# Kernel optimization log

Measured on AMD Instinct MI355X. Metric: run time of the kernel, lower is better.

## Reference

```python
"""Two-layer hybrid diffusion / flow-matching backbone over latent tokens with an un-noised context prefix.

Layer i uses token mixer (i mod 2): 0 = multi-head latent attention (low-rank compressed KV,
decoupled 2-D axial rotary key), 1 = bidirectional order-2 Hyena long convolution. Every layer is
followed by an expert-choice routed SwiGLU mixture of experts. Pre-RMSNorm with adaLN shift/scale/gate
from SiLU(c) (latent tokens) or SiLU(c_ctx) (context tokens), plain gated residual adds, final RMSNorm.

Inputs:  x (BATCH, SEQ, D_MODEL), c (BATCH, D_MODEL), ctx (BATCH, CTX_LEN, D_MODEL), c_ctx (D_MODEL,),
         plus per-layer parameters.
Output:  latent stream (BATCH, SEQ, D_MODEL).
"""
import math
import jax, jax.numpy as jnp
from jax import lax

D_MODEL = 2048
BATCH = 2
SEQ = 4096
DEPTH = 2

GRID_W = 64
CTX_LEN = 256
N_MIXERS = 2
N_MLA_LAYERS = (DEPTH + N_MIXERS - 1) // N_MIXERS
N_HYENA_LAYERS = DEPTH // N_MIXERS
NORM_EPS = 1e-6
MLA_HEADS = 16
MLA_Q_RANK = 512
MLA_KV_RANK = 256
MLA_NOPE_DIM = 128
MLA_ROPE_DIM = 64
MLA_V_DIM = 128
MLA_IN_DIM = MLA_Q_RANK + MLA_KV_RANK + MLA_ROPE_DIM
ROPE_THETA = 10000.0
Q_BLOCK = 128
HYENA_ORDER = 2
HYENA_SHORT = 3
HYENA_BANDS = 16
HYENA_EMB = 1 + 2 * HYENA_BANDS
HYENA_FILTER_WIDTH = 64
HYENA_TARGET = 1e-2
HYENA_FAST_PCT = 0.3
HYENA_SLOW_PCT = 1.5
N_EXPERTS = 16
EC_CAPACITY_FACTOR = 2
EXPERT_FF = 1024


F32 = jnp.float32


def rmsnorm(x, g):
    x32 = x.astype(F32)
    y = x32 * lax.rsqrt(jnp.mean(x32 * x32, axis=-1, keepdims=True) + NORM_EPS)
    return (y * g.astype(F32)).astype(x.dtype)


def ada_modulation(cvec, w, b):
    m = jax.nn.silu(cvec) @ w + b
    return m.reshape(cvec.shape[0], 6, D_MODEL)


def modulate(h, shift, scale):
    return h * (1 + scale[:, None, :]) + shift[:, None, :]


def axial_rope_tables(rows):
    row = jnp.broadcast_to(jnp.arange(rows)[:, None], (rows, GRID_W)).reshape(-1).astype(F32)
    col = jnp.broadcast_to(jnp.arange(GRID_W)[None, :], (rows, GRID_W)).reshape(-1).astype(F32)
    n_freq = MLA_ROPE_DIM // 4
    inv = ROPE_THETA ** (-jnp.arange(n_freq, dtype=F32) / n_freq)
    ang = jnp.concatenate([row[:, None] * inv, col[:, None] * inv], axis=-1)
    return jnp.cos(ang), jnp.sin(ang)


def apply_rope(x, cos, sin):
    half = MLA_ROPE_DIM // 2
    x32 = x.astype(F32)
    x1, x2 = x32[..., :half], x32[..., half:]
    out = jnp.concatenate([x1 * cos - x2 * sin, x2 * cos + x1 * sin], axis=-1)
    return out.astype(x.dtype)


def mla_latents(h, w_in, g_q, g_kv, w_uq, w_ukv, with_queries):
    B, L, _ = h.shape
    if with_queries:
        proj = h @ w_in
        cq, rest = proj[..., :MLA_Q_RANK], proj[..., MLA_Q_RANK:]
    else:
        rest = h @ w_in[:, MLA_Q_RANK:]
    ckv, k_rope = rest[..., :MLA_KV_RANK], rest[..., MLA_KV_RANK:]
    kv = (rmsnorm(ckv, g_kv) @ w_ukv).reshape(B, L, MLA_HEADS, MLA_NOPE_DIM + MLA_V_DIM)
    k_nope, v = kv[..., :MLA_NOPE_DIM], kv[..., MLA_NOPE_DIM:]
    if with_queries:
        q = (rmsnorm(cq, g_q) @ w_uq).reshape(B, L, MLA_HEADS, MLA_NOPE_DIM + MLA_ROPE_DIM)
        return k_nope, k_rope, v, q[..., :MLA_NOPE_DIM], q[..., MLA_NOPE_DIM:]
    return k_nope, k_rope, v


def block_attention(q_nope, q_rope, k_nope, k_rope, v):
    B, L = q_nope.shape[:2]
    nb = L // Q_BLOCK
    scale = (MLA_NOPE_DIM + MLA_ROPE_DIM) ** -0.5

    def split(t):
        return jnp.moveaxis(t.reshape((B, nb, Q_BLOCK) + t.shape[2:]), 1, 0)

    def one_block(args):
        qn, qr = args
        s = jnp.einsum('bqhd,bkhd->bhqk', qn, k_nope) + jnp.einsum('bqhr,bkr->bhqk', qr, k_rope)
        p = jax.nn.softmax(s.astype(F32) * scale, axis=-1).astype(v.dtype)
        return jnp.einsum('bhqk,bkhd->bqhd', p, v)

    o = lax.map(one_block, (split(q_nope), split(q_rope)))
    return jnp.moveaxis(o, 0, 1).reshape(B, L, MLA_HEADS * MLA_V_DIM)


def mla_mixer(h, h_c, rows, ctx_out, w_in, g_q, g_kv, w_uq, w_ukv, w_o):
    cos, sin = axial_rope_tables(rows)
    kn, kr, v, qn, qr = mla_latents(h, w_in, g_q, g_kv, w_uq, w_ukv, True)
    qr = apply_rope(qr, cos[:, None, :], sin[:, None, :])
    kr = apply_rope(kr, cos, sin)
    ctx_side = mla_latents(h_c, w_in, g_q, g_kv, w_uq, w_ukv, ctx_out)
    kn_c, kr_c, v_c = ctx_side[0], ctx_side[1], ctx_side[2]
    o = block_attention(qn, qr,
                        jnp.concatenate([kn, kn_c], axis=1),
                        jnp.concatenate([kr, kr_c], axis=1),
                        jnp.concatenate([v, v_c], axis=1))
    y = o @ w_o
    y_c = None
    if ctx_out:
        y_c = block_attention(ctx_side[3], ctx_side[4], kn_c, kr_c, v_c) @ w_o
    return y, y_c


def hyena_filters(L, w1, b1, w2, b2, w3, b3, freq):
    t = jnp.arange(L, dtype=F32) / L
    w = 2 * math.pi * jnp.arange(L, dtype=F32) / L
    bands = jnp.linspace(1e-4, HYENA_BANDS - 1, HYENA_BANDS, dtype=F32)
    ang = w[:, None] * bands[None, :]
    z = jnp.concatenate([t[:, None], jnp.cos(ang), -jnp.sin(ang)], axis=-1)
    fr = freq.astype(F32)
    a = jnp.sin(fr * (z @ w1.astype(F32) + b1.astype(F32)))
    a = jnp.sin(fr * (a @ w2.astype(F32) + b2.astype(F32)))
    hf = (a @ w3.astype(F32) + b3.astype(F32)).reshape(L, HYENA_ORDER, 2, D_MODEL)
    max_decay = math.log(HYENA_TARGET) / HYENA_FAST_PCT
    min_decay = math.log(HYENA_TARGET) / HYENA_SLOW_PCT
    deltas = jnp.linspace(min_decay, max_decay, D_MODEL, dtype=F32)
    hf = hf * jnp.exp(-t[:, None] * jnp.abs(deltas))[:, None, None, :]
    fwd = hf[:, :, 0]
    bwd = hf[1:, :, 1][::-1]
    k2 = jnp.concatenate([fwd, jnp.zeros((1, HYENA_ORDER, D_MODEL), F32), bwd], axis=0)
    k2 = k2 * lax.rsqrt(jnp.sum(k2 * k2, axis=0, keepdims=True) + NORM_EPS)
    return jnp.fft.rfft(k2, axis=0)


def short_conv(u, w, b):
    L = u.shape[1]
    up = jnp.pad(u, ((0, 0), (1, 1), (0, 0)))
    return up[:, :L] * w[0] + up[:, 1:L + 1] * w[1] + up[:, 2:] * w[2] + b


def long_conv(z, kf, skip):
    L = z.shape[1]
    z32 = z.astype(F32)
    zf = jnp.fft.rfft(z32, n=2 * L, axis=1)
    y = jnp.fft.irfft(zf * kf[None], n=2 * L, axis=1)[:, :L]
    return (y + skip.astype(F32) * z32).astype(z.dtype)


def hyena_mixer(h, w_in, conv_w, conv_b, f_w1, f_b1, f_w2, f_b2, f_w3, f_b3, f_freq, skip, w_out):
    L = h.shape[1]
    u = short_conv(h @ w_in, conv_w, conv_b)
    v, x1, x2 = u[..., :D_MODEL], u[..., D_MODEL:2 * D_MODEL], u[..., 2 * D_MODEL:]
    kf = hyena_filters(L, f_w1, f_b1, f_w2, f_b2, f_w3, f_b3, f_freq)
    z = x1 * long_conv(v, kf[:, 0], skip[0])
    z = x2 * long_conv(z, kf[:, 1], skip[1])
    return z @ w_out


def expert_choice_ffn(h, w_router, w_gate, w_up, w_down):
    B, T, D = h.shape
    cap = EC_CAPACITY_FACTOR * T // N_EXPERTS
    aff = jax.nn.softmax((h @ w_router).astype(F32), axis=-1)
    g, idx = lax.top_k(jnp.swapaxes(aff, 1, 2), cap)
    xg = jax.vmap(lambda hb, ib: hb[ib])(h, idx)
    a = jnp.einsum('becd,edf->becf', xg, w_gate)
    u = jnp.einsum('becd,edf->becf', xg, w_up)
    y = jnp.einsum('becf,efd->becd', jax.nn.silu(a) * u, w_down) * g[..., None].astype(h.dtype)
    return jax.vmap(lambda ib, yb: jnp.zeros((T, D), h.dtype).at[ib.reshape(-1)].add(yb.reshape(-1, D)))(idx, y)


def setup_inputs(seed: int = 0) -> dict:
    key = jax.random.key(seed)
    ks = jax.random.split(key, 32)
    D, E, F = D_MODEL, N_EXPERTS, EXPERT_FF
    nm, nh = N_MLA_LAYERS, N_HYENA_LAYERS

    def nrm(k, shape, scale):
        return jax.random.normal(k, shape, F32) * scale

    return {
        'x': nrm(ks[0], (BATCH, SEQ, D), 1.0),
        'c': nrm(ks[1], (BATCH, D), 1.0),
        'ctx': nrm(ks[2], (BATCH, CTX_LEN, D), 1.0),
        'c_ctx': nrm(ks[3], (D,), 1.0),
        'ada_w': nrm(ks[4], (DEPTH, D, 6 * D), 0.5 * D ** -0.5),
        'ada_b': nrm(ks[5], (DEPTH, 6 * D), 0.01),
        'norm_g': 1.0 + nrm(ks[6], (DEPTH, 2, D), 0.01),
        'final_g': 1.0 + nrm(ks[7], (D,), 0.01),
        'mla_w_in': nrm(ks[8], (nm, D, MLA_IN_DIM), D ** -0.5),
        'mla_g_q': 1.0 + nrm(ks[9], (nm, MLA_Q_RANK), 0.01),
        'mla_g_kv': 1.0 + nrm(ks[10], (nm, MLA_KV_RANK), 0.01),
        'mla_w_uq': nrm(ks[11], (nm, MLA_Q_RANK, MLA_HEADS * (MLA_NOPE_DIM + MLA_ROPE_DIM)), MLA_Q_RANK ** -0.5),
        'mla_w_ukv': nrm(ks[12], (nm, MLA_KV_RANK, MLA_HEADS * (MLA_NOPE_DIM + MLA_V_DIM)), MLA_KV_RANK ** -0.5),
        'mla_w_o': nrm(ks[13], (nm, MLA_HEADS * MLA_V_DIM, D), (MLA_HEADS * MLA_V_DIM) ** -0.5),
        'hy_w_in': nrm(ks[14], (nh, D, 3 * D), D ** -0.5),
        'hy_conv_w': nrm(ks[15], (nh, HYENA_SHORT, 3 * D), 0.6),
        'hy_conv_b': nrm(ks[16], (nh, 3 * D), 0.01),
        'hy_f_w1': nrm(ks[17], (nh, HYENA_EMB, HYENA_FILTER_WIDTH), HYENA_EMB ** -0.5),
        'hy_f_b1': nrm(ks[18], (nh, HYENA_FILTER_WIDTH), 0.1),
        'hy_f_w2': nrm(ks[19], (nh, HYENA_FILTER_WIDTH, HYENA_FILTER_WIDTH), HYENA_FILTER_WIDTH ** -0.5),
        'hy_f_b2': nrm(ks[20], (nh, HYENA_FILTER_WIDTH), 0.1),
        'hy_f_w3': nrm(ks[21], (nh, HYENA_FILTER_WIDTH, HYENA_ORDER * 2 * D), HYENA_FILTER_WIDTH ** -0.5),
        'hy_f_b3': nrm(ks[22], (nh, HYENA_ORDER * 2 * D), 0.01),
        'hy_f_freq': 1.0 + nrm(ks[23], (nh, HYENA_FILTER_WIDTH), 0.1),
        'hy_skip': nrm(ks[24], (nh, HYENA_ORDER, D), 0.5),
        'hy_w_out': nrm(ks[25], (nh, D, D), D ** -0.5),
        'moe_w_router': nrm(ks[26], (DEPTH, D, E), D ** -0.5),
        'moe_w_gate': nrm(ks[27], (DEPTH, E, D, F), D ** -0.5),
        'moe_w_up': nrm(ks[28], (DEPTH, E, D, F), D ** -0.5),
        'moe_w_down': nrm(ks[29], (DEPTH, E, F, D), F ** -0.5),
    }


def reference(x, c, ctx, c_ctx, ada_w, ada_b, norm_g, final_g,
              mla_w_in, mla_g_q, mla_g_kv, mla_w_uq, mla_w_ukv, mla_w_o,
              hy_w_in, hy_conv_w, hy_conv_b, hy_f_w1, hy_f_b1, hy_f_w2, hy_f_b2,
              hy_f_w3, hy_f_b3, hy_f_freq, hy_skip, hy_w_out,
              moe_w_router, moe_w_gate, moe_w_up, moe_w_down):
    ROWS = x.shape[1] // GRID_W
    for i in range(DEPTH):
        kind = i % N_MIXERS
        m = i // N_MIXERS
        ctx_out = any(j % N_MIXERS == 0 for j in range(i + 1, DEPTH))
        ctx_in = ctx_out or kind == 0
        mod = ada_modulation(c, ada_w[i], ada_b[i])
        h = modulate(rmsnorm(x, norm_g[i, 0]), mod[:, 0], mod[:, 1])
        h_c, mod_c = None, None
        if ctx_in:
            mod_c = ada_modulation(c_ctx[None], ada_w[i], ada_b[i])
            h_c = modulate(rmsnorm(ctx, norm_g[i, 0]), mod_c[:, 0], mod_c[:, 1])
        if kind == 0:
            y, y_c = mla_mixer(h, h_c, ROWS, ctx_out, mla_w_in[m], mla_g_q[m], mla_g_kv[m],
                               mla_w_uq[m], mla_w_ukv[m], mla_w_o[m])
        else:
            hp = (hy_w_in[m], hy_conv_w[m], hy_conv_b[m], hy_f_w1[m], hy_f_b1[m], hy_f_w2[m],
                  hy_f_b2[m], hy_f_w3[m], hy_f_b3[m], hy_f_freq[m], hy_skip[m], hy_w_out[m])
            y = hyena_mixer(h, *hp)
            y_c = hyena_mixer(h_c, *hp) if ctx_out else None
        x = x + mod[:, 2][:, None, :] * y
        hm = modulate(rmsnorm(x, norm_g[i, 1]), mod[:, 3], mod[:, 4])
        x = x + mod[:, 5][:, None, :] * expert_choice_ffn(hm, moe_w_router[i], moe_w_gate[i],
                                                          moe_w_up[i], moe_w_down[i])
        if ctx_out:
            ctx = ctx + mod_c[:, 2][:, None, :] * y_c
            hmc = modulate(rmsnorm(ctx, norm_g[i, 1]), mod_c[:, 3], mod_c[:, 4])
            ctx = ctx + mod_c[:, 5][:, None, :] * expert_choice_ffn(hmc, moe_w_router[i], moe_w_gate[i],
                                                                    moe_w_up[i], moe_w_down[i])
    return rmsnorm(x, final_g)
```

## Files before the change

### kernel.hip

```cpp
#include <hip/hip_runtime.h>
#include <cstdio>
#include <cstdint>
namespace pg8 {
#define PG8_LAS __attribute__((address_space(3)))
typedef unsigned short bf16_t;
typedef short bf16x8 __attribute__((ext_vector_type(8)));
typedef float f32x4 __attribute__((ext_vector_type(4)));
typedef unsigned u32x4 __attribute__((ext_vector_type(4)));
constexpr int BM = 256, BK = 64, HALF = 128, HTB = HALF * BK * 2  , STAGE_BYTES = 8 * HTB, NXCD = 8, WGM = 8;

__host__ __device__ __forceinline__ int lds_byte(int r, int c) { const int st = (r >> 4) * 2 + (c >> 5), rr = r & 15, cc = c & 31, ob = rr * 64 + cc * 2; return st * 1024 + (ob ^ (((ob >> 9) & 1) << 5)); }
__host__ __device__ __forceinline__ void stage_rc(int b, int& R, int& C) { const int st = b / 1024, sb = b % 1024, swz = sb ^ (((sb >> 9) & 1) << 5); R = (st >> 1) * 16 + swz / 64; C = (st & 1) * 32 + (swz % 64) / 2; }
__host__ __device__ __forceinline__ int perm32(int rho) { const int n = rho >> 4, i = rho & 15; return 8 * (i >> 2) + 4 * n + (i & 3); }

struct Unit { int pm, pn; };
struct Gemm { const bf16_t* A; const bf16_t* Bt; int M, N, K; };

struct StaticOrder {
    int nM, nN, nwg, G, c;
    __host__ __device__ void init(int M, int N, int G_, int c_) { nM = M / BM; nN = N / BM; nwg = nM * nN; G = G_; c = c_; }
    __host__ __device__ bool next(int i, Unit& u) const {
        const long L = (long)i * G + c; if (L >= nwg) return false;
        int wgid = (int)L; { const int q = nwg / NXCD, r = nwg % NXCD, xcd = wgid % NXCD, off = wgid / NXCD; wgid = (xcd < r ? xcd * (q + 1) : r * (q + 1) + (xcd - r) * q) + off; }
        const int nig = WGM * nN, gid = wgid / nig, fm = gid * WGM, gsz = (nM - fm) < WGM ? (nM - fm) : WGM;
        u.pm = fm + ((wgid % nig) % gsz); u.pn = (wgid % nig) / gsz; return true;
    }
    __device__ __forceinline__ void a_ready(const Unit&) const {}
    __device__ __forceinline__ void done(const Unit&) const {}
};

__device__ __forceinline__ unsigned cvt_pk_bf16(float lo, float hi) { unsigned r; asm volatile("v_cvt_pk_bf16_f32 %0, %1, %2" : "=v"(r) : "v"(lo), "v"(hi)); return r; }
typedef float f32x2 __attribute__((ext_vector_type(2)));
struct EpiF32Plain {
    static constexpr bool PERM = false, AFTER_DRAIN = false;
    float* C; int ldc;
    __device__ __forceinline__ void operator()(const f32x4 (&acc)[2][2][4][2], const Unit& u, int wr, int wc, int fr, int fq) const {
        const int row0 = u.pm * BM + wr * 64 + fr, col0 = u.pn * BM + wc * 32 + 4 * fq;
#pragma unroll
        for (int ai = 0; ai < 2; ++ai)
#pragma unroll
            for (int m = 0; m < 4; ++m) { float* rowp = C + (size_t)(row0 + ai * HALF + m * 16) * ldc + col0;
#pragma unroll
                for (int bj = 0; bj < 2; ++bj)
#pragma unroll
                    for (int n = 0; n < 2; ++n) *(f32x4*)(rowp + bj * HALF + n * 16) = acc[ai][bj][m][n]; }
    }
};
struct EpiBf16Plain {
    static constexpr bool PERM = true, AFTER_DRAIN = false;
    bf16_t* O; int ldc; int pn_mask;
    __device__ __forceinline__ void operator()(const f32x4 (&acc)[2][2][4][2], const Unit& u, int wr, int wc, int fr, int fq) const {
        const int row0 = u.pm * BM + wr * 64 + fr, col0 = (u.pn & pn_mask) * BM + wc * 32 + 8 * fq;
#pragma unroll
        for (int ai = 0; ai < 2; ++ai)
#pragma unroll
            for (int m = 0; m < 4; ++m) { bf16_t* rowp = O + (size_t)(row0 + ai * HALF + m * 16) * ldc + col0;
#pragma unroll
                for (int bj = 0; bj < 2; ++bj) { const f32x4 v0 = acc[ai][bj][m][0], v1 = acc[ai][bj][m][1];
                    u32x4 w; w.x = cvt_pk_bf16(v0[0], v0[1]); w.y = cvt_pk_bf16(v0[2], v0[3]); w.z = cvt_pk_bf16(v1[0], v1[1]); w.w = cvt_pk_bf16(v1[2], v1[3]);
                    *(u32x4*)(rowp + bj * HALF) = w; } }
    }
};
struct EpiQRope {
    static constexpr bool PERM = true, AFTER_DRAIN = false;
    bf16_t* O; const float* cs;
    __device__ __forceinline__ void operator()(const f32x4 (&acc)[2][2][4][2], const Unit& u, int wr, int wc, int fr, int fq) const {
        const int row0 = u.pm * BM + wr * 64 + fr;
#pragma unroll
        for (int ai = 0; ai < 2; ++ai)
#pragma unroll
            for (int m = 0; m < 4; ++m) { const int row = row0 + ai * HALF + m * 16; const int bb = row >= 4352 ? 1 : 0; const int l = row - bb * 4352; const bool lat = l < 4096; const int lp = lat ? l : 0;
#pragma unroll
                for (int bj = 0; bj < 2; ++bj) { const int c0 = u.pn * BM + bj * HALF + wc * 32 + 8 * fq; const int hh = c0 / 192, jj = c0 - hh * 192;
                    f32x4 v0 = acc[ai][bj][m][0], v1 = acc[ai][bj][m][1];
                    if (jj >= 128 && lat) { const f32x4* cp = (const f32x4*)(cs + ((size_t)lp * 32 + ((jj - 128) >> 1)) * 2); const f32x4 ca = cp[0], cb = cp[1];
                        const f32x4 a = v0, b = v1;
                        v0[0] = a[0] * ca[0] - a[1] * ca[1]; v0[1] = a[1] * ca[0] + a[0] * ca[1]; v0[2] = a[2] * ca[2] - a[3] * ca[3]; v0[3] = a[3] * ca[2] + a[2] * ca[3];
                        v1[0] = b[0] * cb[0] - b[1] * cb[1]; v1[1] = b[1] * cb[0] + b[0] * cb[1]; v1[2] = b[2] * cb[2] - b[3] * cb[3]; v1[3] = b[3] * cb[2] + b[2] * cb[3]; }
                    u32x4 w; w.x = cvt_pk_bf16(v0[0], v0[1]); w.y = cvt_pk_bf16(v0[2], v0[3]); w.z = cvt_pk_bf16(v1[0], v1[1]); w.w = cvt_pk_bf16(v1[2], v1[3]);
                    *(u32x4*)(O + (size_t)row * 3072 + c0) = w; } }
    }
};
struct EpiResid {
    static constexpr bool PERM = false, AFTER_DRAIN = false;
    const float* base; float* out; const float* gate; int gstride;
    __device__ __forceinline__ void operator()(const f32x4 (&acc)[2][2][4][2], const Unit& u, int wr, int wc, int fr, int fq) const {
        const int row0 = u.pm * BM + wr * 64 + fr, col0 = u.pn * BM + wc * 32 + 4 * fq; const float* gp = gate + (size_t)(u.pm >> 4) * gstride + col0;
        f32x4 gv[2][2];
#pragma unroll
        for (int bj = 0; bj < 2; ++bj)
#pragma unroll
            for (int n = 0; n < 2; ++n) gv[bj][n] = *(const f32x4*)(gp + bj * HALF + n * 16);
#pragma unroll
        for (int ai = 0; ai < 2; ++ai)
#pragma unroll
            for (int m = 0; m < 4; ++m) { const size_t off = (size_t)(row0 + ai * HALF + m * 16) * 2048 + col0;
#pragma unroll
                for (int bj = 0; bj < 2; ++bj)
#pragma unroll
                    for (int n = 0; n < 2; ++n) { const f32x4 bs = *(const f32x4*)(base + off + bj * HALF + n * 16); *(f32x4*)(out + off + bj * HALF + n * 16) = bs + gv[bj][n] * acc[ai][bj][m][n]; }
                asm volatile("" ::: "memory"); }
    }
};
struct EpiSwiGLU {
    static constexpr bool PERM = true, AFTER_DRAIN = false;
    bf16_t* O;
    __device__ __forceinline__ float silu(float g) const { return g * __builtin_amdgcn_rcpf(1.0f + __builtin_amdgcn_exp2f(-1.4426950408889634f * g)); }
    __device__ __forceinline__ void operator()(const f32x4 (&acc)[2][2][4][2], const Unit& u, int wr, int wc, int fr, int fq) const {
        const int row0 = u.pm * BM + wr * 64 + fr, col0 = (u.pn & 7) * 128 + wc * 32 + 8 * fq;
#pragma unroll
        for (int ai = 0; ai < 2; ++ai)
#pragma unroll
            for (int m = 0; m < 4; ++m) { const f32x4 g0 = acc[ai][0][m][0], g1 = acc[ai][0][m][1], u0 = acc[ai][1][m][0], u1 = acc[ai][1][m][1];
                u32x4 w; w.x = cvt_pk_bf16(silu(g0[0]) * u0[0], silu(g0[1]) * u0[1]); w.y = cvt_pk_bf16(silu(g0[2]) * u0[2], silu(g0[3]) * u0[3]);
                w.z = cvt_pk_bf16(silu(g1[0]) * u1[0], silu(g1[1]) * u1[1]); w.w = cvt_pk_bf16(silu(g1[2]) * u1[2], silu(g1[3]) * u1[3]);
                *(u32x4*)(O + (size_t)(row0 + ai * HALF + m * 16) * 1024 + col0) = w; }
    }
};
struct MoeOrder {
    int G, c;
    __device__ __forceinline__ bool next(int i, Unit& u) const {
        int e, j;
        if (G == 256) { if (i >= 2) return false; e = i * 8 + (c & 7); j = c >> 3; }
        else { const int L = i * G + c; if (L >= 512) return false; e = L >> 5; j = L & 31; }
        u.pm = e * 4 + (j & 3); u.pn = e * 8 + (j >> 2); return true;
    }
    __device__ __forceinline__ void a_ready(const Unit&) const {}
    __device__ __forceinline__ void done(const Unit&) const {}
};

template <class Epi, class Sched, bool ALIGN_EPI = false, bool SP2 = false>
__device__ __forceinline__ void gemm_phase(PG8_LAS unsigned char* lds, const Gemm g, const Sched& S, const Epi& E) {
    const int tid = threadIdx.x, wid = __builtin_amdgcn_readfirstlane(tid >> 6), lane = tid & 63, wr = wid >> 2, wc = wid & 3, fr = lane & 15, fq = lane >> 4;
    const int K = g.K, nt = K / BK;
    unsigned voffA[2], voffB[2];
#pragma unroll
    for (int i = 0; i < 2; ++i) { int R, C; stage_rc(tid * 16 + i * 8192, R, C); const int Rb = Epi::PERM ? ((R & ~31) + perm32(R & 31)) : R;
        voffA[i] = (unsigned)(R * K + C) * 2u; voffB[i] = (unsigned)(Rb * K + C) * 2u; }
    const size_t kstep = (size_t)(BK * 2);
    const size_t hstep = (size_t)HALF * K * 2;
    const size_t tstep = 2 * hstep;
    const unsigned ldsw = (unsigned)wid * 1024u;
    const int aoff = lds_byte(wr * 64 + fr, fq * 8), boff = lds_byte(wc * 32 + fr, fq * 8);
#define PG8_SA(b, h) (((b) * 2 + (h)) * HTB)
#define PG8_SB(b, h) ((4 + (b) * 2 + (h)) * HTB)
#define PG8_STAGE(bufoff, gbase, voff) do { _Pragma("unroll") for (int _i = 0; _i < 2; ++_i) \
        __builtin_amdgcn_global_load_lds((const unsigned*)((const char*)(gbase) + (voff)[_i]), (PG8_LAS unsigned*)(lds + (bufoff) + ldsw + _i * 8192), 16, 0, 0); } while (0)
#define PG8_LDA(dst, b, h) do { _Pragma("unroll") for (int m = 0; m < 4; ++m) _Pragma("unroll") for (int k = 0; k < 2; ++k) dst[m][k] = *(const PG8_LAS bf16x8*)(lds + PG8_SA(b, h) + aoff + m * 2048 + k * 1024); } while (0)
#define PG8_LDB(dst, b, h) do { _Pragma("unroll") for (int n = 0; n < 2; ++n) _Pragma("unroll") for (int k = 0; k < 2; ++k) dst[n][k] = *(const PG8_LAS bf16x8*)(lds + PG8_SB(b, h) + boff + n * 2048 + k * 1024); } while (0)
#define PG8_MMA(ai, bj, At, Bt) do { __builtin_amdgcn_s_setprio(1); _Pragma("unroll") for (int m = 0; m < 4; ++m) _Pragma("unroll") for (int n = 0; n < 2; ++n) _Pragma("unroll") for (int k = 0; k < 2; ++k) \
        acc[ai][bj][m][n] = __builtin_amdgcn_mfma_f32_16x16x32_bf16(Bt[n][k], At[m][k], acc[ai][bj][m][n], 0, 0, 0); __builtin_amdgcn_s_setprio(0); } while (0)
#define PG8_WAIT_V(n) asm volatile("s_waitcnt vmcnt(" #n ")" ::: "memory")
#define PG8_WAIT_L(n) asm volatile("s_waitcnt lgkmcnt(" #n ")" ::: "memory")
#define PG8_BAR __builtin_amdgcn_s_barrier()
#define PG8_SCHED __builtin_amdgcn_sched_barrier(0)
    Unit cur, nxt; int ui = 0;
    if (!S.next(0, cur)) return;
    f32x4 acc[2][2][4][2];
#pragma unroll
    for (int a = 0; a < 2; ++a)
#pragma unroll
        for (int b = 0; b < 2; ++b)
#pragma unroll
            for (int m = 0; m < 4; ++m)
#pragma unroll
                for (int n = 0; n < 2; ++n) acc[a][b][m][n] = (f32x4){0.f, 0.f, 0.f, 0.f};
    bf16x8 At[4][2], B0[2][2], B1[2][2];
    const char* cA = (const char*)g.A + (size_t)cur.pm * tstep; const char* cB = (const char*)g.Bt + (size_t)cur.pn * tstep;
    S.a_ready(cur);
    if constexpr (SP2) {
        PG8_STAGE(PG8_SB(0, 0), cB, voffB); PG8_STAGE(PG8_SB(0, 1), cB + hstep, voffB); PG8_STAGE(PG8_SA(0, 0), cA, voffA); PG8_STAGE(PG8_SA(0, 1), cA + hstep, voffA);
        if (wr == 1) PG8_BAR;
        PG8_WAIT_V(2); PG8_BAR;
        PG8_STAGE(PG8_SB(1, 0), cB + kstep, voffB); PG8_STAGE(PG8_SA(1, 0), cA + kstep, voffA); PG8_STAGE(PG8_SB(1, 1), cB + hstep + kstep, voffB);
        PG8_WAIT_V(6); PG8_BAR;
    } else {
        PG8_STAGE(PG8_SB(0, 0), cB, voffB); PG8_STAGE(PG8_SA(0, 0), cA, voffA); PG8_STAGE(PG8_SB(0, 1), cB + hstep, voffB); PG8_STAGE(PG8_SA(0, 1), cA + hstep, voffA);
        if (wr == 1) PG8_BAR;
        PG8_WAIT_V(4); PG8_BAR;
        PG8_STAGE(PG8_SB(1, 0), cB + kstep, voffB); PG8_STAGE(PG8_SA(1, 0), cA + kstep, voffA); PG8_STAGE(PG8_SB(1, 1), cB + hstep + kstep, voffB);
        PG8_WAIT_V(6); PG8_BAR;
    }
    for (;;) {
        const bool has_next = S.next(ui + 1, nxt);
        const char* nA = has_next ? (const char*)g.A + (size_t)nxt.pm * tstep : cA; const char* nB = has_next ? (const char*)g.Bt + (size_t)nxt.pn * tstep : cB;
        for (int t = 0; t < nt; t += 2) {
            const bool last = (t == nt - 2);
            const char* a1 = cA + (size_t)(t + 1) * kstep;
            const char* a2 = last ? nA : cA + (size_t)(t + 2) * kstep; const char* b2 = last ? nB : cB + (size_t)(t + 2) * kstep;
            const char* a3 = a2 + kstep; const char* b3 = b2 + kstep;
            if (last && has_next) S.a_ready(nxt);
            if constexpr (SP2) {
            PG8_LDB(B0, 0, 0); PG8_LDB(B1, 0, 1); PG8_SCHED; PG8_LDA(At, 0, 0); PG8_STAGE(PG8_SA(1, 1), a1 + hstep, voffA);
            PG8_WAIT_V(8); PG8_WAIT_L(0); PG8_BAR; PG8_MMA(0, 0, At, B0); PG8_MMA(0, 1, At, B1); PG8_BAR; PG8_SCHED;
            PG8_LDA(At, 0, 1); PG8_STAGE(PG8_SB(0, 0), b2, voffB); PG8_STAGE(PG8_SB(0, 1), b2 + hstep, voffB); PG8_STAGE(PG8_SA(0, 0), a2, voffA);
            PG8_WAIT_V(8); PG8_WAIT_L(0); PG8_BAR; PG8_MMA(1, 0, At, B0); PG8_MMA(1, 1, At, B1); PG8_BAR; PG8_SCHED;
            PG8_LDB(B0, 1, 0); PG8_LDB(B1, 1, 1); PG8_SCHED; PG8_LDA(At, 1, 0); PG8_STAGE(PG8_SA(0, 1), a2 + hstep, voffA);
            PG8_WAIT_V(8); PG8_WAIT_L(0); PG8_BAR; PG8_MMA(0, 0, At, B0); PG8_MMA(0, 1, At, B1); PG8_BAR; PG8_SCHED;
            PG8_LDA(At, 1, 1); PG8_STAGE(PG8_SB(1, 0), b3, voffB); PG8_STAGE(PG8_SB(1, 1), b3 + hstep, voffB); PG8_STAGE(PG8_SA(1, 0), a3, voffA);
            PG8_WAIT_V(8); PG8_WAIT_L(0); PG8_BAR; PG8_MMA(1, 0, At, B0); PG8_MMA(1, 1, At, B1); PG8_BAR; PG8_SCHED;
            } else {
            PG8_LDB(B0, 0, 0); PG8_SCHED; PG8_LDA(At, 0, 0); PG8_STAGE(PG8_SA(1, 1), a1 + hstep, voffA);
            PG8_WAIT_L(8); PG8_BAR; PG8_WAIT_L(0); PG8_MMA(0, 0, At, B0); PG8_BAR; PG8_SCHED;
            PG8_LDB(B1, 0, 1); PG8_STAGE(PG8_SB(0, 0), b2, voffB);
            PG8_BAR; PG8_WAIT_L(0); PG8_MMA(0, 1, At, B1); PG8_BAR;
            PG8_LDA(At, 0, 1); PG8_STAGE(PG8_SA(0, 0), a2, voffA);
            PG8_BAR; PG8_WAIT_L(0); PG8_MMA(1, 0, At, B0); PG8_BAR; PG8_SCHED;
            PG8_STAGE(PG8_SB(0, 1), b2 + hstep, voffB);
            PG8_WAIT_V(6); PG8_BAR; PG8_MMA(1, 1, At, B1); PG8_BAR;
            PG8_LDB(B0, 1, 0); PG8_SCHED; PG8_LDA(At, 1, 0); PG8_STAGE(PG8_SA(0, 1), a2 + hstep, voffA);
            PG8_WAIT_L(8); PG8_BAR; PG8_WAIT_L(0); PG8_MMA(0, 0, At, B0); PG8_BAR; PG8_SCHED;
            PG8_LDB(B1, 1, 1); PG8_STAGE(PG8_SB(1, 0), b3, voffB);
            PG8_BAR; PG8_WAIT_L(0); PG8_MMA(0, 1, At, B1); PG8_BAR;
            PG8_LDA(At, 1, 1); PG8_STAGE(PG8_SA(1, 0), a3, voffA);
            PG8_BAR; PG8_WAIT_L(0); PG8_MMA(1, 0, At, B0); PG8_BAR; PG8_SCHED;
            PG8_STAGE(PG8_SB(1, 1), b3 + hstep, voffB);
            PG8_WAIT_V(6); PG8_BAR; PG8_MMA(1, 1, At, B1); PG8_BAR;
            }
        }
        if constexpr (ALIGN_EPI) { if (wr == 0) PG8_BAR; }
        if constexpr (!Epi::AFTER_DRAIN) { E(acc, cur, wr, wc, fr, fq); S.done(cur); }
        if (!has_next) break;
#pragma unroll
        for (int a = 0; a < 2; ++a)
#pragma unroll
            for (int b = 0; b < 2; ++b)
#pragma unroll
                for (int m = 0; m < 4; ++m)
#pragma unroll
                    for (int n = 0; n < 2; ++n) acc[a][b][m][n] = (f32x4){0.f, 0.f, 0.f, 0.f};
        cur = nxt; cA = nA; cB = nB; ++ui;
        if constexpr (ALIGN_EPI) { if (wr == 1) PG8_BAR; }
    }
    PG8_WAIT_V(0);
    if constexpr (!ALIGN_EPI) { if (wr == 0) PG8_BAR; }
    PG8_BAR;
    if constexpr (Epi::AFTER_DRAIN) { E.fused(acc, cur, wr, wc, fr, fq, lds, wid, lane); S.done(cur); }
#undef PG8_SA
#undef PG8_SB
#undef PG8_STAGE
#undef PG8_LDA
#undef PG8_LDB
#undef PG8_MMA
#undef PG8_WAIT_V
#undef PG8_WAIT_L
#undef PG8_BAR
#undef PG8_SCHED
}
}
#define GAS __attribute__((address_space(1)))
#define LAS __attribute__((address_space(3)))
typedef unsigned short bf16;
typedef unsigned v4u __attribute__((ext_vector_type(4)));
typedef unsigned v2u __attribute__((ext_vector_type(2)));
typedef float f32x4 __attribute__((ext_vector_type(4)));
typedef float f32x2 __attribute__((ext_vector_type(2)));
typedef float f32x16 __attribute__((ext_vector_type(16)));
typedef short bf16x8 __attribute__((ext_vector_type(8)));
typedef short s16x4 __attribute__((ext_vector_type(4)));
typedef GAS unsigned gu32;
#define RLX_AGENT __ATOMIC_RELAXED, __HIP_MEMORY_SCOPE_AGENT
#define LDS_WAIT() asm volatile("s_waitcnt lgkmcnt(0)" ::: "memory")
#define VM_WAIT() asm volatile("s_waitcnt vmcnt(0)" ::: "memory")
__device__ __forceinline__ unsigned pk2(float lo, float hi) { unsigned r; asm volatile("v_cvt_pk_bf16_f32 %0, %1, %2" : "=v"(r) : "v"(lo), "v"(hi)); return r; }
__device__ __forceinline__ float bf_lo(unsigned w) { return __uint_as_float(w << 16); }
__device__ __forceinline__ float bf_hi(unsigned w) { return __uint_as_float(w & 0xffff0000u); }
__device__ __forceinline__ float bf1(bf16 h) { return __uint_as_float(((unsigned)h) << 16); }
__device__ __forceinline__ float wave_sum(float v) {
#pragma unroll
    for (int o = 1; o < 64; o <<= 1) v += __shfl_xor(v, o);
    return v;
}
__device__ __forceinline__ int wave_sum_i(int v) {
#pragma unroll
    for (int o = 1; o < 64; o <<= 1) v += __shfl_xor(v, o);
    return v;
}

#define XB_TMO      128
#define XB_XCNT(j)  (256  + 64 * (j))
#define XB_XSUB(j)  (1280 + 64 * (j))
#define XB_XGEN(j)  (2304 + 64 * (j))
#define XB_TOP      3328
#define XB_TOPGEN   3392
#define XCD_BAR_WORDS 3456
#define XB_SPIN_CAP (1u << 18)

__device__ __forceinline__ unsigned xb_ld(unsigned* p)              { return __hip_atomic_load(p, __ATOMIC_RELAXED, __HIP_MEMORY_SCOPE_AGENT); }
__device__ __forceinline__ unsigned xb_add(unsigned* p, unsigned v) { return __hip_atomic_fetch_add(p, v, __ATOMIC_RELAXED, __HIP_MEMORY_SCOPE_AGENT); }
__device__ __forceinline__ unsigned xb_xcc_id() { return (unsigned)__builtin_amdgcn_s_getreg((3 << 11) | 20) & 0xFu; }
#define XB_SPIN(cond, bar) do { unsigned _sp = 0; while (cond) { __builtin_amdgcn_s_sleep(1); \
    if ((++_sp & 255u) == 0u) { if (xb_ld(&(bar)[XB_TMO])) break; if (_sp > XB_SPIN_CAP) { atomicAdd(&(bar)[XB_TMO], 1u); break; } } } } while (0)

struct XcdBarrier {
    unsigned* bar; unsigned x;
    volatile LAS unsigned* st;
};

__device__ __forceinline__ XcdBarrier xcd_barrier_post(unsigned* bar, volatile LAS unsigned* st) {
    XcdBarrier b; b.bar = bar; b.x = xb_xcc_id(); b.st = st;
    if (threadIdx.x == 0) (void)xb_add(&bar[XB_XCNT(b.x)], 1u);
    return b;
}
__device__ __forceinline__ void xcd_barrier_complete(unsigned* bar, unsigned x, unsigned& nloc, unsigned& nx) {
    const unsigned G = gridDim.x * gridDim.y * gridDim.z;
    unsigned sum, cnt, mine, sp = 0u;
    for (;;) {
        sum = 0u; cnt = 0u; mine = 0u;
#pragma unroll
        for (unsigned j = 0; j < 16; ++j) { const unsigned c = xb_ld(&bar[XB_XCNT(j)]); sum += c; cnt += (c > 0u) ? 1u : 0u; mine = (j == x) ? c : mine; }
        if (sum == G) break;
        __builtin_amdgcn_s_sleep(1);
        if ((++sp & 255u) == 0u) { if (xb_ld(&bar[XB_TMO])) break; if (sp > XB_SPIN_CAP) { atomicAdd(&bar[XB_TMO], 1u); break; } }
    }
    nloc = mine > 0u ? mine : 1u; nx = cnt > 0u ? cnt : 1u;
}

__device__ __forceinline__ void xcd_barrier(const XcdBarrier& b) {
    asm volatile("s_waitcnt vmcnt(0)" ::: "memory");
    __syncthreads();
    if (threadIdx.x == 0) {
        unsigned* bar = b.bar;
        __builtin_amdgcn_s_waitcnt(0);
        unsigned nloc = b.st[0], nx = b.st[1];
        if (nloc == 0u) { xcd_barrier_complete(bar, b.x, nloc, nx); b.st[0] = nloc; b.st[1] = nx; }
        const unsigned old = xb_add(&bar[XB_XSUB(b.x)], 1u);
        const unsigned gen = old / nloc;
        if (old + 1u == (gen + 1u) * nloc) {
            __builtin_amdgcn_fence(__ATOMIC_RELEASE, "agent");
            asm volatile("s_waitcnt vmcnt(0)" ::: "memory");
            const unsigned og = xb_add(&bar[XB_TOP], 1u);
            const unsigned tg = og / nx;
            if (og + 1u == (tg + 1u) * nx) xb_add(&bar[XB_TOPGEN], 1u);
            else XB_SPIN(xb_ld(&bar[XB_TOPGEN]) == tg, bar);
            __builtin_amdgcn_fence(__ATOMIC_ACQUIRE, "agent");
            xb_add(&bar[XB_XGEN(b.x)], 1u);
            asm volatile("s_waitcnt vmcnt(0)" ::: "memory");
        } else {
            XB_SPIN(xb_ld(&bar[XB_XGEN(b.x)]) == gen, bar);
            __builtin_amdgcn_fence(__ATOMIC_ACQUIRE, "agent");
            asm volatile("s_waitcnt vmcnt(0)" ::: "memory");
        }
    }
    __syncthreads();
}

constexpr int NWAVES = 8;
constexpr int DM = 2048, NB = 2, SEQ = 4096, CTXL = 256, LT = SEQ + CTXL  , MT = NB * LT  , MX = NB * SEQ  ;
constexpr int NH = 16, QRANK = 512, KVRANK = 256, INDIM = 832, INPAD = 1024, QW = NH * 192  , KVW = NH * 256  ;
constexpr int NE = 16, CAP = 512, FFD = 1024, MROWS = NB * NE * CAP  ;
constexpr float EPS = 1e-6f;
constexpr size_t MiB = 1u << 20;
constexpr size_t WS_CTL = 0, CTL_ZERO_BYTES = 1 * MiB;
constexpr size_t WS_MOD = 64 * 1024;
constexpr size_t WS_CS = 1 * MiB, WS_A2T = 2 * MiB, WS_A2R = 3 * MiB, WS_TW = 4 * MiB  , WS_AFF = 5 * MiB  , WS_TOK = 5 * MiB + 512 * 1024  ;
constexpr size_t WS_WIN = 8 * MiB, WS_WUQ = 12 * MiB, WS_WUKV = 15 * MiB, WS_WO = 17 * MiB, WS_HYWOUT = 25 * MiB, WS_HYWIN = 33 * MiB;
constexpr size_t WS_WGU = 64 * MiB  , WS_WD = 320 * MiB  ;
constexpr size_t WS_H = 448 * MiB  , WS_PROJ = 482 * MiB  , WS_CQN = 516 * MiB, WS_CKVN = 525 * MiB, WS_KROPE = 530 * MiB;
constexpr size_t WS_Q = 532 * MiB, WS_KV = 583 * MiB, WS_O = 651 * MiB, WS_X1 = 683 * MiB  , WS_XG = 747 * MiB, WS_ACT = 811 * MiB, WS_Y = 843 * MiB, WS_END = 907 * MiB;
constexpr size_t WS_U = 532 * MiB  , WS_ZT = 628 * MiB  , WS_Z = 482 * MiB  ;
constexpr int CW_TMO = 0, CW_BAR = 4096;
constexpr int LDS_BYTES = 155648, MISC_OFF = 153600;
constexpr int NPHASE = 21;

struct Frame {
    LAS unsigned char* lds; unsigned char* ldsg;
    int tid, lane, wave, vcu, G;
    float* out; unsigned char* ws;
};
__device__ __forceinline__ const float* arg_in(int i) {
    const __attribute__((address_space(4))) unsigned long long* ka = (const __attribute__((address_space(4))) unsigned long long*)__builtin_amdgcn_kernarg_segment_ptr();
    asm volatile("" : "+s"(ka));
    return (const float*)(const __attribute__((address_space(1))) float*)ka[i];
}
#define WSP(T, off) ((T*)(F.ws + (off)))

__device__ __forceinline__ int uq_srccol(int n) { const int hh = n / 192, jj = n - hh * 192; if (jj < 128) return n; const int r = jj - 128; return hh * 192 + 128 + (r >> 1) + 32 * (r & 1); }
template <bool VEC>
__device__ __forceinline__ void transpose_item(const float* src, int N, int c0, int k0, bf16* dst, int K, LAS float* scr, int lane) {
    if constexpr (VEC) {
        const float* s = src + (size_t)k0 * N + c0 + (lane & 15) * 4;
        f32x4 v[16];
#pragma unroll
        for (int i = 0; i < 16; ++i) v[i] = *(const f32x4*)(s + (size_t)(4 * i + (lane >> 4)) * N);
#pragma unroll
        for (int i = 0; i < 16; ++i) { LAS float* d = scr + (4 * i + (lane >> 4)) * 65 + (lane & 15) * 4; d[0] = v[i][0]; d[1] = v[i][1]; d[2] = v[i][2]; d[3] = v[i][3]; }
    } else {
        const int sc = uq_srccol(c0 + lane);
        const float* s = src + (size_t)k0 * N + sc;
#pragma unroll 16
        for (int kk = 0; kk < 64; ++kk) scr[kk * 65 + lane] = s[(size_t)kk * N];
    }
    LDS_WAIT(); asm volatile("" ::: "memory");
    const int c = lane & 7;
#pragma unroll
    for (int jj = 0; jj < 8; ++jj) { const int n = (lane >> 3) + 8 * jj; const LAS float* s = scr + (8 * c) * 65 + n;
        v4u o; o.x = pk2(s[0 * 65], s[1 * 65]); o.y = pk2(s[2 * 65], s[3 * 65]); o.z = pk2(s[4 * 65], s[5 * 65]); o.w = pk2(s[6 * 65], s[7 * 65]);
        *(v4u*)(dst + (size_t)n * K + k0 + 8 * c) = o; }
    LDS_WAIT(); asm volatile("" ::: "memory");
}
__device__ __forceinline__ float silu_f(float x) { return x / (1.0f + __expf(-x)); }

__device__ __forceinline__ void p0_prologue(Frame& F) {
    const int gw = F.vcu * NWAVES + F.wave, NGW = F.G * NWAVES;
#ifndef NO_PA
    {
        LAS float* scr = (LAS float*)(F.lds + F.wave * 16640);
        constexpr int I0 = 32 * 13, I1 = 8 * 48, I2 = 4 * 64, I3 = 32 * 32, I4 = 32 * 32, I5 = 32 * 96, I6 = 32 * 1024, I7 = 32 * 512;
        constexpr int NITEMS = I0 + I1 + I2 + I3 + I4 + I5 + I6 + I7;
#pragma unroll 1
        for (int it = gw; it < NITEMS; it += NGW) {
            int r = it; const float* src; int N, c0, k0, K; bf16* dst; bool vec = true;
            if (r < I0) { const int kb = r / 13, nb = r % 13; src = arg_in(8); N = INDIM; c0 = nb * 64; k0 = kb * 64; K = DM; dst = WSP(bf16, WS_WIN) + (size_t)nb * 64 * DM; }
            else if ((r -= I0) < I1) { const int kb = r / 48, nb = r % 48; src = arg_in(11); N = QW; c0 = nb * 64; k0 = kb * 64; K = QRANK; dst = WSP(bf16, WS_WUQ) + (size_t)nb * 64 * QRANK; vec = false; }
            else if ((r -= I1) < I2) { const int kb = r / 64, nb = r % 64; src = arg_in(12); N = KVW; c0 = nb * 64; k0 = kb * 64; K = KVRANK; dst = WSP(bf16, WS_WUKV) + (size_t)nb * 64 * KVRANK; }
            else if ((r -= I2) < I3) { const int kb = r / 32, nb = r % 32; src = arg_in(13); N = DM; c0 = nb * 64; k0 = kb * 64; K = DM; dst = WSP(bf16, WS_WO) + (size_t)nb * 64 * DM; }
            else if ((r -= I3) < I4) { const int kb = r / 32, nb = r % 32; src = arg_in(25); N = DM; c0 = nb * 64; k0 = kb * 64; K = DM; dst = WSP(bf16, WS_HYWOUT) + (size_t)nb * 64 * DM; }
            else if ((r -= I4) < I5) { const int kb = r / 96, nb = r % 96; src = arg_in(14); N = 3 * DM; c0 = nb * 64; k0 = kb * 64; K = DM; dst = WSP(bf16, WS_HYWIN) + (size_t)nb * 64 * DM; }
            else if ((r -= I5) < I6) { const int le = r >> 10, q = r & 1023, kb = q >> 5, nb = q & 31;
                src = (((nb >> 1) & 1) ? arg_in(28) : arg_in(27)) + (size_t)le * DM * FFD; N = FFD; c0 = (nb >> 2) * 128 + (nb & 1) * 64; k0 = kb * 64; K = DM; dst = WSP(bf16, WS_WGU) + ((size_t)le * 2048 + nb * 64) * DM; }
            else { r -= I6; const int le = r >> 9, q = r & 511, kb = q >> 5, nb = q & 31;
                src = arg_in(29) + (size_t)le * FFD * DM; N = DM; c0 = nb * 64; k0 = kb * 64; K = FFD; dst = WSP(bf16, WS_WD) + ((size_t)le * 2048 + nb * 64) * FFD; }
            if (vec) transpose_item<true>(src, N, c0, k0, dst, K, scr, F.lane); else transpose_item<false>(src, N, c0, k0, dst, K, scr, F.lane);
        }
    }
#endif
    __syncthreads();
#ifndef NO_PB
    {
        LAS float* sv = (LAS float*)F.lds;
        LAS float* part = sv + 3 * DM;
        { const float* cin = arg_in(1); const float* cctx = arg_in(3);
        for (int i = F.tid; i < 3 * DM; i += 512) { const float cv = i < 2 * DM ? cin[i] : cctx[i - 2 * DM]; sv[i] = silu_f(cv); } }
        __syncthreads();
        float* mod = WSP(float, WS_MOD); const float* adaw = arg_in(4); const float* adab = arg_in(5);
        const int q = F.tid % 24, kg = F.tid / 24;
        for (int un = F.vcu; un < 256; un += F.G) {
            const int layer = un >> 7, n0 = (un & 127) * 96;
            const float* W = adaw + (size_t)layer * DM * 6 * DM + n0 + q * 4;
            f32x4 a0 = {0.f, 0.f, 0.f, 0.f}, a1 = a0, a2 = a0;
            if (kg < 21) {
#pragma unroll 8
                for (int k = kg; k < DM; k += 21) { const f32x4 w = *(const f32x4*)(W + (size_t)k * (6 * DM)); a0 += sv[k] * w; a1 += sv[DM + k] * w; a2 += sv[2 * DM + k] * w; }
                LAS float* pp = part + kg * 288 + q * 4;
                *(LAS f32x4*)pp = a0; *(LAS f32x4*)(pp + 96) = a1; *(LAS f32x4*)(pp + 192) = a2;
            }
            __syncthreads();
            if (F.tid < 288) { const int m = F.tid / 96, nn = F.tid % 96; float s = adab[(size_t)layer * 6 * DM + n0 + nn];
#pragma unroll
                for (int g = 0; g < 21; ++g) s += part[g * 288 + F.tid];
                mod[((size_t)layer * 3 + m) * 6 * DM + n0 + nn] = s; }
            __syncthreads();
        }
    }
#endif
    __syncthreads();
#ifndef NO_PC
    {
        LAS float* h1s = (LAS float*)F.lds;
        const float* w1 = arg_in(17); const float* b1 = arg_in(18); const float* w2 = arg_in(19); const float* b2 = arg_in(20); const float* fr = arg_in(23);
        float* a2T = WSP(float, WS_A2T); float* a2R = WSP(float, WS_A2R);
        const int lp = F.tid >> 6, j = F.tid & 63;
        for (int un = F.vcu; un < SEQ / 8; un += F.G) {
            const int l = un * 8 + lp;
            const float t = (float)l / (float)SEQ, w = 6.283185307179586f * (float)l / (float)SEQ;
            float pre = b1[j] + t * w1[j];
#pragma unroll
            for (int i = 0; i < 16; ++i) { const float band = 1e-4f + (float)i * ((15.0f - 1e-4f) / 15.0f); const float ang = w * band;
                pre += cosf(ang) * w1[(1 + i) * 64 + j] - sinf(ang) * w1[(17 + i) * 64 + j]; }
            const float f = fr[j];
            __syncthreads();
            h1s[lp * 64 + j] = sinf(f * pre);
            __syncthreads();
            float p2 = b2[j];
#pragma unroll 8
            for (int i = 0; i < 64; ++i) p2 += h1s[lp * 64 + i] * w2[i * 64 + j];
            const float a = sinf(f * p2);
            a2T[(size_t)j * SEQ + l] = a;
            if (l >= 1) a2R[(size_t)j * SEQ + (SEQ - l)] = a; else a2R[(size_t)j * SEQ] = 0.f;
        }
    }
#endif
#ifndef NO_PD
    {
        f32x2* cs = WSP(f32x2, WS_CS);
        for (int i = F.vcu * 512 + F.tid; i < SEQ * 32; i += F.G * 512) { const int l = i >> 5, q = i & 31; const float pos = (float)((q < 16) ? (l >> 6) : (l & 63));
            const float inv = powf(10000.0f, -(float)(q & 15) / 16.0f); const float ang = pos * inv; cs[i] = (f32x2){cosf(ang), sinf(ang)}; }
        f32x2* tw = WSP(f32x2, WS_TW);
        for (int i = F.vcu * 512 + F.tid; i < 8192; i += F.G * 512) { float s, c; if (i < 4096) sincospif((float)i / 2048.0f, &s, &c); else sincospif((float)(i - 4096) / 4096.0f, &s, &c); tw[i] = (f32x2){c, -s}; }
    }
#endif
}

__device__ __forceinline__ void norm_store(const f32x4 (&v)[8], float rstd, const float* g, const float* shift, const float* scale, bf16* orow, int lane) {
#pragma unroll
    for (int j = 0; j < 8; ++j) { const int c = 4 * (64 * j + lane); const f32x4 g4 = *(const f32x4*)(g + c), sh = *(const f32x4*)(shift + c), sc = *(const f32x4*)(scale + c);
        const f32x4 y = v[j] * rstd * g4 * (1.0f + sc) + sh; v2u o; o.x = pk2(y[0], y[1]); o.y = pk2(y[2], y[3]); *(v2u*)(orow + c) = o; }
}
__device__ __forceinline__ void p1_norm0(Frame& F) {
    const int gw = F.vcu * NWAVES + F.wave, NGW = F.G * NWAVES;
    const float* mod = WSP(float, WS_MOD); bf16* H = WSP(bf16, WS_H); const float* xin = arg_in(0); const float* cin = arg_in(2); const float* ng = arg_in(6);
    for (int row = gw; row < MT; row += NGW) {
        const int b = row >= LT ? 1 : 0, r = row - b * LT; const bool lat = r < SEQ;
        const float* xr = lat ? xin + ((size_t)b * SEQ + r) * DM : cin + ((size_t)b * CTXL + (r - SEQ)) * DM;
        const float* mr = mod + (size_t)(lat ? b : 2) * 6 * DM;
        f32x4 v[8]; float s = 0.f;
#pragma unroll
        for (int j = 0; j < 8; ++j) { v[j] = *(const f32x4*)(xr + 4 * (64 * j + F.lane)); s += (v[j][0] * v[j][0] + v[j][1] * v[j][1]) + (v[j][2] * v[j][2] + v[j][3] * v[j][3]); }
        const float rstd = 1.0f / sqrtf(wave_sum(s) * (1.0f / DM) + EPS);
        norm_store(v, rstd, ng, mr, mr + DM, H + (size_t)row * DM, F.lane);
    }
}
__device__ __forceinline__ void p3_latent(Frame& F) {
    const int gw = F.vcu * NWAVES + F.wave, NGW = F.G * NWAVES;
    const float* proj = WSP(float, WS_PROJ); bf16* cqn = WSP(bf16, WS_CQN); bf16* ckvn = WSP(bf16, WS_CKVN); bf16* kro = WSP(bf16, WS_KROPE); const f32x2* cs = WSP(f32x2, WS_CS);
    const float* gq = arg_in(9); const float* gkv = arg_in(10);
    for (int row = gw; row < MT; row += NGW) {
        const float* pr = proj + (size_t)row * INPAD; const int l = row % LT;
        const f32x4 q0 = *(const f32x4*)(pr + 4 * F.lane), q1 = *(const f32x4*)(pr + 256 + 4 * F.lane), kv = *(const f32x4*)(pr + 512 + 4 * F.lane);
        float sq = (q0[0] * q0[0] + q0[1] * q0[1]) + (q0[2] * q0[2] + q0[3] * q0[3]) + (q1[0] * q1[0] + q1[1] * q1[1]) + (q1[2] * q1[2] + q1[3] * q1[3]);
        float sk = (kv[0] * kv[0] + kv[1] * kv[1]) + (kv[2] * kv[2] + kv[3] * kv[3]);
        const float rq = 1.0f / sqrtf(wave_sum(sq) * (1.0f / QRANK) + EPS), rk = 1.0f / sqrtf(wave_sum(sk) * (1.0f / KVRANK) + EPS);
        { const f32x4 g0 = *(const f32x4*)(gq + 4 * F.lane), g1 = *(const f32x4*)(gq + 256 + 4 * F.lane), g2 = *(const f32x4*)(gkv + 4 * F.lane);
          const f32x4 y0 = q0 * rq * g0, y1 = q1 * rq * g1, y2 = kv * rk * g2;
          v2u o; o.x = pk2(y0[0], y0[1]); o.y = pk2(y0[2], y0[3]); *(v2u*)(cqn + (size_t)row * QRANK + 4 * F.lane) = o;
          o.x = pk2(y1[0], y1[1]); o.y = pk2(y1[2], y1[3]); *(v2u*)(cqn + (size_t)row * QRANK + 256 + 4 * F.lane) = o;
          o.x = pk2(y2[0], y2[1]); o.y = pk2(y2[2], y2[3]); *(v2u*)(ckvn + (size_t)row * KVRANK + 4 * F.lane) = o; }
        if (F.lane < 32) { const float x1 = pr[768 + F.lane], x2 = pr[800 + F.lane]; float o1 = x1, o2 = x2;
            if (l < SEQ) { const f32x2 c = cs[(size_t)l * 32 + F.lane]; o1 = x1 * c.x - x2 * c.y; o2 = x2 * c.x + x1 * c.y; }
            ((unsigned*)(kro + (size_t)row * 64))[F.lane] = pk2(o1, o2); }
    }
}
__device__ __forceinline__ void p8_norm_router(Frame& F, int layer) {
    const int gw = F.vcu * NWAVES + F.wave, NGW = F.G * NWAVES;
    const float* X = WSP(float, WS_X1); bf16* H = WSP(bf16, WS_H); float* aff = WSP(float, WS_AFF);
    const float* mod = WSP(float, WS_MOD) + (size_t)layer * 3 * 6 * DM; const float* g = arg_in(6) + (size_t)(layer * 2 + 1) * DM;
    LAS float* wr = (LAS float*)F.lds;
    __syncthreads();
    { const float* W = arg_in(26) + (size_t)layer * DM * NE;
      for (int i = F.tid; i < DM * NE / 4; i += 512) { const int c = i >> 2, q = i & 3; *(LAS f32x4*)(wr + c * 16 + (c >> 2) * 4 + q * 4) = *(const f32x4*)(W + (size_t)i * 4); } }
    __syncthreads();
    for (int row = gw; row < MX; row += NGW) {
        const int b = row >> 12, t = row & 4095; const float* xr = X + (size_t)row * DM; const float* shift = mod + (size_t)b * 6 * DM + 3 * DM; const float* scale = shift + DM;
        f32x4 v[8]; float s = 0.f;
#pragma unroll
        for (int j = 0; j < 8; ++j) { v[j] = *(const f32x4*)(xr + 4 * (64 * j + F.lane)); s += (v[j][0] * v[j][0] + v[j][1] * v[j][1]) + (v[j][2] * v[j][2] + v[j][3] * v[j][3]); }
        const float rstd = 1.0f / sqrtf(wave_sum(s) * (1.0f / DM) + EPS);
        f32x4 lg[4] = {{0.f, 0.f, 0.f, 0.f}, {0.f, 0.f, 0.f, 0.f}, {0.f, 0.f, 0.f, 0.f}, {0.f, 0.f, 0.f, 0.f}};
#pragma unroll
        for (int j = 0; j < 8; ++j) { const int c = 4 * (64 * j + F.lane); const f32x4 g4 = *(const f32x4*)(g + c), sh = *(const f32x4*)(shift + c), sc = *(const f32x4*)(scale + c);
            const f32x4 y = v[j] * rstd * g4 * (1.0f + sc) + sh; v2u o; o.x = pk2(y[0], y[1]); o.y = pk2(y[2], y[3]); *(v2u*)(H + (size_t)row * DM + c) = o;
            const LAS float* wp = wr + c * 16 + (c >> 2) * 4;
#pragma unroll
            for (int q = 0; q < 4; ++q) {
#pragma unroll
                for (int e4 = 0; e4 < 4; ++e4) lg[e4] += y[q] * *(const LAS f32x4*)(wp + q * 16 + e4 * 4); } }
        float lv[16];
#pragma unroll
        for (int e = 0; e < 16; ++e) lv[e] = wave_sum(lg[e >> 2][e & 3]);
        float mx = lv[0];
#pragma unroll
        for (int e = 1; e < 16; ++e) mx = fmaxf(mx, lv[e]);
        float den = 0.f;
#pragma unroll
        for (int e = 0; e < 16; ++e) { lv[e] = __expf(lv[e] - mx); den += lv[e]; }
        float mine = 0.f;
#pragma unroll
        for (int e = 0; e < 16; ++e) mine = (F.lane == e) ? lv[e] : mine;
        if (F.lane < 16) aff[((size_t)b * NE + F.lane) * SEQ + t] = mine / den;
    }
    __syncthreads();
}
__device__ __forceinline__ void p9_select_gather(Frame& F) {
    const float* aff = WSP(float, WS_AFF); int* tok = WSP(int, WS_TOK); const bf16* H = WSP(bf16, WS_H); bf16* XG = WSP(bf16, WS_XG);
    LAS int* red = (LAS int*)F.lds;
    LAS int* sel = (LAS int*)(F.lds + 256);
    for (int un = F.vcu; un < NB * NE * 8; un += F.G) {
        const int be = un >> 3, part = un & 7, b = be >> 4, e = be & 15;
        const float* ar = aff + (size_t)be * SEQ + 8 * F.tid;
        const f32x4 a0 = *(const f32x4*)ar, a1 = *(const f32x4*)(ar + 4);
        unsigned key[8] = {__float_as_uint(a0[0]), __float_as_uint(a0[1]), __float_as_uint(a0[2]), __float_as_uint(a0[3]), __float_as_uint(a1[0]), __float_as_uint(a1[1]), __float_as_uint(a1[2]), __float_as_uint(a1[3])};
        __syncthreads();
        unsigned prefix = 0u;
        for (int bit = 30; bit >= 0; --bit) {
            const unsigned cand = prefix | (1u << bit); int c = 0;
#pragma unroll
            for (int i = 0; i < 8; ++i) c += (key[i] >= cand) ? 1 : 0;
            c = wave_sum_i(c);
            LAS int* slot = red + (bit & 1) * 8;
            if (F.lane == 0) slot[F.wave] = c;
            __syncthreads();
            int tot = 0;
#pragma unroll
            for (int w = 0; w < 8; ++w) tot += slot[w];
            if (tot >= CAP) prefix = cand;
        }
        int cgt = 0, ceq = 0;
#pragma unroll
        for (int i = 0; i < 8; ++i) { cgt += (key[i] > prefix) ? 1 : 0; ceq += (key[i] == prefix) ? 1 : 0; }
        int pk = (ceq << 16) | cgt, inc = pk;
#pragma unroll
        for (int o = 1; o < 64; o <<= 1) { const int y = __shfl_up(inc, o); if (F.lane >= o) inc += y; }
        __syncthreads();
        if (F.lane == 63) red[16 + F.wave] = inc;
        __syncthreads();
        int wpre = 0, total = 0;
#pragma unroll
        for (int w = 0; w < 8; ++w) { const int x = red[16 + w]; if (w < F.wave) wpre += x; total += x; }
        const int exc = wpre + inc - pk;
        const int need = CAP - (total & 0xffff);
        int eqb = exc >> 16, gtb = exc & 0xffff;
        int slotv[8];
#pragma unroll
        for (int i = 0; i < 8; ++i) { const bool gt = key[i] > prefix, eq = key[i] == prefix; const bool s = gt || (eq && eqb < need);
            const int before = gtb + (eqb < need ? eqb : need);
            slotv[i] = s ? before : -1; gtb += gt ? 1 : 0; eqb += eq ? 1 : 0; }
#pragma unroll
        for (int i = 0; i < 8; ++i) if (slotv[i] >= 0) sel[slotv[i]] = 8 * F.tid + i;
        if (part == 0) { int* tr = tok + (size_t)be * SEQ + 8 * F.tid; *(int4*)tr = make_int4(slotv[0], slotv[1], slotv[2], slotv[3]); *(int4*)(tr + 4) = make_int4(slotv[4], slotv[5], slotv[6], slotv[7]); }
        __syncthreads();
#pragma unroll
        for (int i = 0; i < 8; ++i) { const int sl = part * 64 + F.wave * 8 + i; const int t = sel[sl];
            const v4u* src = (const v4u*)(H + ((size_t)b * SEQ + t) * DM) + F.lane; v4u* dst = (v4u*)(XG + ((size_t)e * 1024 + b * CAP + sl) * DM) + F.lane;
            const v4u r0 = src[0], r1 = src[64], r2 = src[128], r3 = src[192]; dst[0] = r0; dst[64] = r1; dst[128] = r2; dst[192] = r3; }
        __syncthreads();
    }
}
template <bool FINAL>
__device__ __forceinline__ void p12_combine_norm(Frame& F, int layer) {
    const int gw = F.vcu * NWAVES + F.wave, NGW = F.G * NWAVES;
    float* X = WSP(float, WS_X1); bf16* H = WSP(bf16, WS_H); const float* aff = WSP(float, WS_AFF); const int* tok = WSP(int, WS_TOK); const bf16* Y = WSP(bf16, WS_Y);
    const float* modl = WSP(float, WS_MOD) + (size_t)layer * 3 * 6 * DM; const float* gfin = FINAL ? arg_in(7) : arg_in(6) + (size_t)((layer + 1) * 2) * DM;
    for (int row = gw; row < MX; row += NGW) {
        const int b = row >> 12, t = row & 4095; float* xr = X + (size_t)row * DM; const float* g5 = modl + (size_t)b * 6 * DM + 5 * DM;
        f32x4 v[8], acc[8];
#pragma unroll
        for (int j = 0; j < 8; ++j) { v[j] = *(const f32x4*)(xr + 4 * (64 * j + F.lane)); acc[j] = (f32x4){0.f, 0.f, 0.f, 0.f}; }
        int sv = -1; float av = 0.f;
        if (F.lane < 16) { sv = tok[((size_t)b * NE + F.lane) * SEQ + t]; av = aff[((size_t)b * NE + F.lane) * SEQ + t]; }
#pragma unroll
        for (int e = 0; e < 16; ++e) { const int s = __builtin_amdgcn_readlane(sv, e); const float a = __builtin_bit_cast(float, __builtin_amdgcn_readlane(__builtin_bit_cast(int, av), e));
            if (s >= 0) { const bf16* yr = Y + ((size_t)e * 1024 + b * CAP + s) * DM;
#pragma unroll
                for (int j = 0; j < 8; ++j) { const v2u w = *(const v2u*)(yr + 4 * (64 * j + F.lane)); acc[j] += a * (f32x4){bf_lo(w.x), bf_hi(w.x), bf_lo(w.y), bf_hi(w.y)}; } } }
        float s2 = 0.f;
#pragma unroll
        for (int j = 0; j < 8; ++j) { const f32x4 g4 = *(const f32x4*)(g5 + 4 * (64 * j + F.lane)); v[j] += g4 * acc[j]; s2 += (v[j][0] * v[j][0] + v[j][1] * v[j][1]) + (v[j][2] * v[j][2] + v[j][3] * v[j][3]); }
        const float rstd = 1.0f / sqrtf(wave_sum(s2) * (1.0f / DM) + EPS);
        if constexpr (FINAL) {
#pragma unroll
            for (int j = 0; j < 8; ++j) { const int c = 4 * (64 * j + F.lane); *(f32x4*)(F.out + (size_t)row * DM + c) = v[j] * rstd * *(const f32x4*)(gfin + c); }
        } else {
#pragma unroll
            for (int j = 0; j < 8; ++j) *(f32x4*)(xr + 4 * (64 * j + F.lane)) = v[j];
            const float* m1 = WSP(float, WS_MOD) + (size_t)(layer + 1) * 3 * 6 * DM + (size_t)b * 6 * DM;
            norm_store(v, rstd, gfin, m1, m1 + DM, H + (size_t)row * DM, F.lane);
        }
    }
}
__device__ __forceinline__ void p15_transpose(Frame& F) {
    const int gw = F.vcu * NWAVES + F.wave, NGW = F.G * NWAVES;
    const bf16* ZT = WSP(bf16, WS_ZT); bf16* Z = WSP(bf16, WS_Z);
    LAS bf16* scr = (LAS bf16*)(F.lds + F.wave * 8704);
    for (int tl = gw; tl < (DM / 64) * (MX / 64); tl += NGW) {
        const int dt = tl & 31, tt = tl >> 5;
#pragma unroll
        for (int i = 0; i < 8; ++i) { const int d = 8 * i + (F.lane >> 3); const v4u w = *(const v4u*)(ZT + (size_t)(dt * 64 + d) * MX + tt * 64 + (F.lane & 7) * 8);
            LAS bf16* p = scr + d * 68 + (F.lane & 7) * 8; *(LAS v2u*)p = (v2u){w.x, w.y}; *(LAS v2u*)(p + 4) = (v2u){w.z, w.w}; }
        LDS_WAIT(); asm volatile("" ::: "memory");
#pragma unroll
        for (int i = 0; i < 8; ++i) { const int tk = 8 * i + (F.lane >> 3), d0 = (F.lane & 7) * 8; unsigned short h[8];
#pragma unroll
            for (int q = 0; q < 8; ++q) h[q] = scr[(d0 + q) * 68 + tk];
            v4u o; o.x = h[0] | ((unsigned)h[1] << 16); o.y = h[2] | ((unsigned)h[3] << 16); o.z = h[4] | ((unsigned)h[5] << 16); o.w = h[6] | ((unsigned)h[7] << 16);
            *(v4u*)(Z + (size_t)(tt * 64 + tk) * DM + dt * 64 + d0) = o; }
        LDS_WAIT(); asm volatile("" ::: "memory");
    }
}

namespace att {
constexpr int NW = 8, QBLK = 32, KVBLK = 64, KROW = 384  ;
constexpr float SCALE = 0.07216878364870322f;
constexpr float THR = 8.f;
#ifndef ATT_SDEPTH
#define ATT_SDEPTH 1
#endif
constexpr int SDEPTH = ATT_SDEPTH;
constexpr int SHM_V = KVBLK * 128 * 2, SHM_K = KVBLK * KROW, SHM_QR = 2 * SHM_V + 2 * SHM_K + NW * 64 * 4  , SHM_ATTN = SHM_QR + NW * 4096;
#define KSWZ(row, colB) ((row) * 384 + ((colB) ^ (((row) & 7) << 4)))
#define SBAR() __builtin_amdgcn_sched_barrier(0)
__device__ __forceinline__ int crow(int r, int hi) { return (r & 3) + 8 * (r >> 2) + 4 * hi; }
__device__ __forceinline__ void partialSM(f32x16& p0, f32x16& p1, float& m_reg, float& mn, float& alpha) {
  constexpr float C = SCALE * 1.4426950408889634f;
  float pmax = p0[0];
#pragma unroll
  for (int r = 1; r < 16; ++r) pmax = fmaxf(pmax, p0[r]);
#pragma unroll
  for (int r = 0; r < 16; ++r) pmax = fmaxf(pmax, p1[r]);
  { auto rr = __builtin_amdgcn_permlane32_swap(__float_as_uint(pmax), __float_as_uint(pmax), false, false);
    pmax = fmaxf(__uint_as_float(rr[0]), __uint_as_float(rr[1])); }
  if (__builtin_expect(__all(pmax - m_reg <= THR / SCALE), 1)) { mn = m_reg; alpha = 1.f; }
  else { mn = fmaxf(m_reg, pmax); alpha = __builtin_amdgcn_exp2f((m_reg - mn) * C); m_reg = mn; }
  const float mnC = -mn * C;
#pragma unroll
  for (int r = 0; r < 16; ++r) p0[r] = fmaf(p0[r], C, mnC);
#pragma unroll
  for (int r = 0; r < 16; ++r) p1[r] = fmaf(p1[r], C, mnC);
#pragma unroll
  for (int r = 0; r < 16; ++r) p0[r] = __builtin_amdgcn_exp2f(p0[r]);
}
__device__ __forceinline__ void finishSM(f32x16& p0, f32x16& p1, float alpha, float& l_reg, bf16x8& pa0, bf16x8& pa1, bf16x8& pa2, bf16x8& pa3) {
#pragma unroll
  for (int r = 0; r < 16; ++r) p1[r] = __builtin_amdgcn_exp2f(p1[r]);
  float ps = 0;
#pragma unroll
  for (int r = 0; r < 16; ++r) ps += p0[r];
#pragma unroll
  for (int r = 0; r < 16; ++r) ps += p1[r];
  { auto rr = __builtin_amdgcn_permlane32_swap(__float_as_uint(ps), __float_as_uint(ps), false, false);
    ps = __uint_as_float(rr[0]) + __uint_as_float(rr[1]); }
  l_reg = l_reg * alpha + ps;
#define PK4(P, BASE, OUT) do { unsigned a0 = pk2(P[BASE + 0], P[BASE + 1]), a1 = pk2(P[BASE + 2], P[BASE + 3]);   \
    unsigned b0 = pk2(P[BASE + 4], P[BASE + 5]), b1 = pk2(P[BASE + 6], P[BASE + 7]);                              \
    auto r0 = __builtin_amdgcn_permlane32_swap(a0, b0, false, false); auto r1 = __builtin_amdgcn_permlane32_swap(a1, b1, false, false); \
    v4u w = {r0[0], r1[0], r0[1], r1[1]}; OUT = *reinterpret_cast<bf16x8*>(&w); } while (0)
  PK4(p0, 0, pa0); PK4(p0, 8, pa1); PK4(p1, 0, pa2); PK4(p1, 8, pa3);
#undef PK4
}
__device__ __forceinline__ void qkt(f32x16& p0, f32x16& p1, const char* Ks, const bf16x8* qr, const char* qL, const int (&kb)[4]) {
  p0 = f32x16{}; p1 = f32x16{};
#pragma unroll
  for (int d0 = 0; d0 < 12; ++d0) {
    const bf16x8 qf = d0 < 8 ? qr[d0 < 8 ? d0 : 0] : *reinterpret_cast<const bf16x8*>(qL + (d0 - 8) * 1024);
    const bf16x8 b0 = *reinterpret_cast<const bf16x8*>(Ks + kb[d0 & 3] + (d0 >> 2) * 128);
    const bf16x8 b1 = *reinterpret_cast<const bf16x8*>(Ks + kb[d0 & 3] + (d0 >> 2) * 128 + 32 * 384);
    p0 = __builtin_amdgcn_mfma_f32_32x32x16_bf16(b0, qf, p0, 0, 0, 0);
    p1 = __builtin_amdgcn_mfma_f32_32x32x16_bf16(b1, qf, p1, 0, 0, 0); }
}
__device__ __forceinline__ int v_st(int k, int c) { const int kk = (k & ~0xC) | ((k & 4) << 1) | ((k & 8) >> 1); return ((kk >> 3) * 4 + (c >> 5)) * 512 + ((kk & 7) * 32 + (c & 31)) * 2; }
__device__ __forceinline__ int v_rd_base(int lane) { return ((lane & 3) << 3) | (((lane >> 2) & 3) << 6) | (((lane >> 4) & 1) << 5) | (((lane >> 5) & 1) << 8); }
constexpr int v_rd_off(int d0, int ks, int half) { return d0 * 512 + ks * 4096 + half * 2048; }
template <int OFF> __device__ __forceinline__ s16x4 tr_read(int vb) {
  s16x4 r; asm volatile("ds_read_b64_tr_b16 %0, %1 offset:%2" : "=&v"(r) : "v"(vb), "i"(OFF) : "memory"); return r;
}
template <int D0> __device__ __forceinline__ void pv_one(f32x16& od, int vb, bf16x8 pa0, bf16x8 pa1, bf16x8 pa2, bf16x8 pa3) {
  const s16x4 l0 = tr_read<v_rd_off(D0, 0, 0)>(vb), h0 = tr_read<v_rd_off(D0, 0, 1)>(vb), l1 = tr_read<v_rd_off(D0, 1, 0)>(vb), h1 = tr_read<v_rd_off(D0, 1, 1)>(vb);
  const s16x4 l2 = tr_read<v_rd_off(D0, 2, 0)>(vb), h2 = tr_read<v_rd_off(D0, 2, 1)>(vb), l3 = tr_read<v_rd_off(D0, 3, 0)>(vb), h3 = tr_read<v_rd_off(D0, 3, 1)>(vb);
  asm volatile("s_waitcnt lgkmcnt(0)" ::: "memory"); SBAR();
#define PKV(L, H) (bf16x8){L[0], L[1], L[2], L[3], H[0], H[1], H[2], H[3]}
  od = __builtin_amdgcn_mfma_f32_32x32x16_bf16(pa0, PKV(l0, h0), od, 0, 0, 0);
  od = __builtin_amdgcn_mfma_f32_32x32x16_bf16(pa1, PKV(l1, h1), od, 0, 0, 0);
  od = __builtin_amdgcn_mfma_f32_32x32x16_bf16(pa2, PKV(l2, h2), od, 0, 0, 0);
  od = __builtin_amdgcn_mfma_f32_32x32x16_bf16(pa3, PKV(l3, h3), od, 0, 0, 0);
#undef PKV
}
__device__ __forceinline__ void pv_d0(f32x16* o, int vb, bf16x8 pa0, bf16x8 pa1, bf16x8 pa2, bf16x8 pa3) {
  pv_one<0>(o[0], vb, pa0, pa1, pa2, pa3); pv_one<1>(o[1], vb, pa0, pa1, pa2, pa3); pv_one<2>(o[2], vb, pa0, pa1, pa2, pa3); pv_one<3>(o[3], vb, pa0, pa1, pa2, pa3);
}
__device__ __forceinline__ void attn_body(const bf16* __restrict__ Qb, const bf16* __restrict__ Kn, const bf16* __restrict__ Kr, const bf16* __restrict__ Vh, bf16* __restrict__ Ob, int seq, char* lds) {
  constexpr int LDQ = 3072, LDK = 4096, LDR = 64, LDO = 2048;
  const int tid = threadIdx.x, wid = tid >> 6, lane = tid & 63, r32 = lane & 31, hi = lane >> 5;
  char* V_lds = lds; char* K_lds = lds + 2 * SHM_V;
  float* ws = (float*)(lds + 2 * SHM_V + 2 * SHM_K) + wid * 64; float* li_l = ws; float* al_l = ws + 32;
  float m_reg = -1e30f, l_reg = 0; f32x16 o[4] = {}; bf16x8 qr[8];
  char* qL = lds + SHM_QR + wid * 4096 + lane * 16;
  const bf16* Qw = Qb + (unsigned)((wid * QBLK + r32) * LDQ + hi * 8);
#pragma unroll
  for (int d0 = 0; d0 < 8; ++d0) qr[d0] = *reinterpret_cast<const bf16x8*>(Qw + d0 * 16);
#pragma unroll
  for (int d0 = 8; d0 < 12; ++d0) *reinterpret_cast<bf16x8*>(qL + (d0 - 8) * 1024) = *reinterpret_cast<const bf16x8*>(Qw + d0 * 16);
  const int sr = tid >> 4, sc = (tid & 15) * 8, vst0 = v_st(sr, sc), vst1 = v_st(32 + sr, sc);
  const int rr = tid >> 3, rc = (tid & 7) * 8;
  const unsigned o_s0 = (unsigned)(sr * LDK + sc), o_s1 = (unsigned)((32 + sr) * LDK + sc), o_r = (unsigned)(rr * LDR + rc);
  int kb[4];
#pragma unroll
  for (int q = 0; q < 4; ++q) kb[q] = r32 * 384 + ((q * 32 + hi * 16) ^ ((r32 & 7) << 4));
  const int vb0 = (int)(uintptr_t)V_lds + v_rd_base(lane);
  struct { bf16x8 vs0, vs1, ks0, ks1, kr0; } sr_[SDEPTH];
#define SLOAD(i, k0) do { const bf16* Vt = Vh + (size_t)(k0) * LDK; const bf16* Kt = Kn + (size_t)(k0) * LDK; const bf16* Rt = Kr + (size_t)(k0) * LDR; \
    sr_[i].vs0 = *(const bf16x8*)(Vt + o_s0); sr_[i].vs1 = *(const bf16x8*)(Vt + o_s1); sr_[i].ks0 = *(const bf16x8*)(Kt + o_s0); sr_[i].ks1 = *(const bf16x8*)(Kt + o_s1); \
    sr_[i].kr0 = *(const bf16x8*)(Rt + o_r); } while (0)
#define SWRITE(b, i) do { *(bf16x8*)(V_lds + (b) * SHM_V + vst0) = sr_[i].vs0; *(bf16x8*)(V_lds + (b) * SHM_V + vst1) = sr_[i].vs1; const int kc = sc * 2;               \
    *(bf16x8*)(K_lds + (b) * SHM_K + KSWZ(sr, kc)) = sr_[i].ks0; *(bf16x8*)(K_lds + (b) * SHM_K + KSWZ(32 + sr, kc)) = sr_[i].ks1;                       \
    *(bf16x8*)(K_lds + (b) * SHM_K + KSWZ(rr, 256 + rc * 2)) = sr_[i].kr0; } while (0)
#define SWAIT() do { if constexpr (SDEPTH == 2) asm volatile("s_waitcnt vmcnt(5)" ::: "memory"); else asm volatile("s_waitcnt vmcnt(0)" ::: "memory"); } while (0)
#define RESC(a) do { if (__any((a) < 1.f)) { if (hi == 0) al_l[r32] = (a); asm volatile("s_waitcnt lgkmcnt(0)" ::: "memory"); \
    _Pragma("unroll") for (int d = 0; d < 4; ++d) _Pragma("unroll") for (int r = 0; r < 16; ++r) o[d][r] *= al_l[crow(r, hi)]; } } while (0)
  f32x16 pA0, pA1, pB0, pB1; float mnA, mnB, alA, alB; bf16x8 pa0, pa1, pa2, pa3; const int NT = seq / KVBLK;
  constexpr int SE = 0, SO = SDEPTH - 1;
  SLOAD(SE, 0); asm volatile("s_waitcnt vmcnt(0)" ::: "memory"); SWRITE(0, SE); __syncthreads();
  qkt(pA0, pA1, K_lds, qr, qL, kb); partialSM(pA0, pA1, m_reg, mnA, alA);
  SLOAD(SO, KVBLK); if constexpr (SDEPTH == 2) { if (2 < NT) SLOAD(SE, 2 * KVBLK); }
  SWAIT(); SWRITE(1, SO); __syncthreads();
  for (int j = 1; j + 1 < NT; j += 2) {
    SBAR(); qkt(pB0, pB1, K_lds + SHM_K, qr, qL, kb);
    finishSM(pA0, pA1, alA, l_reg, pa0, pa1, pa2, pa3); SBAR();
    SLOAD(SO, (j + SDEPTH) * KVBLK); SBAR();
    pv_d0(o, vb0, pa0, pa1, pa2, pa3); partialSM(pB0, pB1, m_reg, mnB, alB);
    __syncthreads(); SWAIT(); SWRITE(0, SE);
    RESC(alB); __syncthreads();
    SBAR(); qkt(pA0, pA1, K_lds, qr, qL, kb);
    finishSM(pB0, pB1, alB, l_reg, pa0, pa1, pa2, pa3); SBAR();
    if (SDEPTH == 1 || j + 3 < NT) SLOAD(SE, (j + 1 + SDEPTH) * KVBLK); SBAR();
    pv_d0(o, vb0 + SHM_V, pa0, pa1, pa2, pa3); partialSM(pA0, pA1, m_reg, mnA, alA);
    __syncthreads(); SWAIT(); SWRITE(1, SO);
    RESC(alA); __syncthreads();
  }
  SBAR(); qkt(pB0, pB1, K_lds + SHM_K, qr, qL, kb);
  finishSM(pA0, pA1, alA, l_reg, pa0, pa1, pa2, pa3); SBAR();
  pv_d0(o, vb0, pa0, pa1, pa2, pa3); partialSM(pB0, pB1, m_reg, mnB, alB);
  __syncthreads(); RESC(alB);
  finishSM(pB0, pB1, alB, l_reg, pa0, pa1, pa2, pa3); SBAR();
  pv_d0(o, vb0 + SHM_V, pa0, pa1, pa2, pa3);
  if (hi == 0) li_l[r32] = l_reg; asm volatile("s_waitcnt lgkmcnt(0)" ::: "memory");
  float rli[16];
#pragma unroll
  for (int r = 0; r < 16; ++r) rli[r] = __builtin_amdgcn_rcpf(li_l[crow(r, hi)]);
  bf16* Ow = Ob + (size_t)(wid * QBLK) * LDO;
#pragma unroll
  for (int r = 0; r < 16; ++r) { const int orow = crow(r, hi);
#pragma unroll
    for (int d0 = 0; d0 < 4; ++d0) Ow[(unsigned)(orow * LDO + d0 * 32 + r32)] = (bf16)(pk2(o[d0][r] * rli[r], 0.f) & 0xffffu); }
#undef SLOAD
#undef SWRITE
#undef SWAIT
#undef RESC
}
}
__device__ __forceinline__ void p6_attention(Frame& F) {
    const bf16* Q = WSP(bf16, WS_Q); const bf16* KV = WSP(bf16, WS_KV); const bf16* KR = WSP(bf16, WS_KROPE); bf16* O = WSP(bf16, WS_O);
    const int nun = NB * NH * (SEQ / 256);
    for (int i = 0; ; ++i) {
        int bh, qb;
        if (F.G == 256) { if (i >= 2) break; const int x = blockIdx.x & 7, j = blockIdx.x >> 3; bh = (i * 8 + x) * 2 + (j >> 4); qb = j & 15; }
        else { const int L = i * F.G + (int)blockIdx.x; if (L >= nun) break; bh = L >> 4; qb = L & 15; }
        const int b = bh >> 4, h = bh & 15;
        __syncthreads();
        att::attn_body(Q + ((size_t)b * LT + qb * 256) * QW + h * 192, KV + (size_t)b * LT * KVW + h * 256, KR + (size_t)b * LT * 64, KV + (size_t)b * LT * KVW + h * 256 + 128,
                       O + ((size_t)b * SEQ + qb * 256) * DM + h * 128, LT, (char*)F.ldsg);
    }
    __syncthreads();
}

namespace hy {
typedef float cpx __attribute__((ext_vector_type(2)));
__device__ __forceinline__ cpx cmul(cpx a, cpx b) { return (cpx){a.x * b.x - a.y * b.y, a.x * b.y + a.y * b.x}; }
__device__ __forceinline__ cpx cmulc(cpx a, cpx b) { return (cpx){a.x * b.x + a.y * b.y, a.y * b.x - a.x * b.y}; }
__device__ __forceinline__ cpx cadd(cpx a, cpx b) { return a + b; }
__device__ __forceinline__ cpx csub(cpx a, cpx b) { return a - b; }
template <int S> __device__ __forceinline__ cpx mul_i(cpx a) { return S < 0 ? (cpx){a.y, -a.x} : (cpx){-a.y, a.x}; }
template <int S> __device__ __forceinline__ void dft4(cpx& x0, cpx& x1, cpx& x2, cpx& x3) {
    const cpx t0 = cadd(x0, x2), t1 = csub(x0, x2), t2 = cadd(x1, x3), t3 = mul_i<S>(csub(x1, x3));
    x0 = cadd(t0, t2); x2 = csub(t0, t2); x1 = cadd(t1, t3); x3 = csub(t1, t3);
}
template <int S> __device__ __forceinline__ cpx tw16(cpx a, int m) {
    constexpr float C1 = 0.9238795325112867f, S1 = 0.3826834323650898f, R = 0.7071067811865476f;
    cpx w;
    switch (m) { case 0: return a; case 1: w = (cpx){C1, -S1}; break; case 2: w = (cpx){R, -R}; break; case 3: w = (cpx){S1, -C1}; break; case 4: w = (cpx){0.f, -1.f}; break; case 6: w = (cpx){-R, -R}; break; default: w = (cpx){-C1, S1}; break; }
    if (S > 0) w.y = -w.y;
    return cmul(a, w);
}
template <int S> __device__ __forceinline__ void dft16(cpx (&v)[16]) {
#pragma unroll
    for (int a = 0; a < 4; ++a) { dft4<S>(v[a], v[a + 4], v[a + 8], v[a + 12]);
#pragma unroll
        for (int d = 1; d < 4; ++d) v[a + 4 * d] = tw16<S>(v[a + 4 * d], a * d); }
#pragma unroll
    for (int d = 0; d < 4; ++d) dft4<S>(v[4 * d], v[4 * d + 1], v[4 * d + 2], v[4 * d + 3]);
}
__device__ __forceinline__ constexpr int SL(int k) { return 4 * (k & 3) + (k >> 2); }
__device__ __forceinline__ int PI(int i) { return i + (i >> 4); }
typedef LAS cpx* lbuf;
__device__ __forceinline__ void fwd12(lbuf buf, int j, const cpx* __restrict__ TW) {
    cpx v[16]; asm volatile("" : "+v"(j));
#pragma unroll
    for (int n = 0; n < 16; ++n) v[n] = buf[PI(n * 256 + j)];
    dft16<-1>(v);
#pragma unroll
    for (int k = 0; k < 16; ++k) buf[PI(k * 256 + j)] = k ? cmul(v[SL(k)], TW[(j * k) & 4095]) : v[SL(k)];
    __syncthreads(); asm volatile("" : "+v"(j));
    const int k1 = j >> 4, n3 = j & 15;
#pragma unroll
    for (int n = 0; n < 16; ++n) v[n] = buf[PI(k1 * 256 + n * 16 + n3)];
    dft16<-1>(v);
#pragma unroll
    for (int k = 0; k < 16; ++k) buf[PI(k1 * 256 + k * 16 + n3)] = k ? cmul(v[SL(k)], TW[(16 * n3 * k) & 4095]) : v[SL(k)];
    __syncthreads();
}
__device__ __forceinline__ void inv21(lbuf buf, int j, const cpx* __restrict__ TW) {
    cpx v[16]; asm volatile("" : "+v"(j));
    const int k1 = j >> 4, n3 = j & 15;
#pragma unroll
    for (int k = 0; k < 16; ++k) { const cpx x = buf[PI(k1 * 256 + k * 16 + n3)]; v[k] = k ? cmulc(x, TW[(16 * n3 * k) & 4095]) : x; }
    dft16<1>(v);
#pragma unroll
    for (int n = 0; n < 16; ++n) buf[PI(k1 * 256 + n * 16 + n3)] = v[SL(n)];
    __syncthreads(); asm volatile("" : "+v"(j));
#pragma unroll
    for (int k = 0; k < 16; ++k) { const cpx x = buf[PI(k * 256 + j)]; v[k] = k ? cmulc(x, TW[(j * k) & 4095]) : x; }
    dft16<1>(v);
#pragma unroll
    for (int n = 0; n < 16; ++n) buf[PI(n * 256 + j)] = v[SL(n)];
    __syncthreads();
}
template <int ORDER> __device__ __forceinline__ void conv_core(lbuf bufX, lbuf bufW, int e, int j, float scale, const cpx* __restrict__ TW) {
    lbuf bx = bufX + e * 4352; lbuf bw = bufW + e * 4352;
    fwd12(bx, j, TW);
    cpx v[16], u[16]; asm volatile("" : "+v"(j));
#pragma unroll
    for (int n = 0; n < 16; ++n) v[n] = bx[PI(j * 16 + n)];
    dft16<-1>(v);
    const int k1 = j >> 4, k2 = j & 15; const float hs = 0.5f * scale;
#pragma unroll
    for (int k3 = 0; k3 < 16; ++k3) { const int k = k1 + 16 * k2 + 256 * k3; const int kp = e ? 4095 - k : ((4096 - k) & 4095);
        const int posp = (kp & 15) * 256 + ((kp >> 4) & 15) * 16 + (kp >> 8);
        const cpx wf = bw[PI(j * 16 + k3)], wp = bw[PI(posp)];
        const cpx K = ORDER == 0 ? (cpx){(wf.x + wp.x) * hs, (wf.y - wp.y) * hs} : (cpx){(wf.y + wp.y) * hs, -(wf.x - wp.x) * hs};
        u[k3] = cmul(v[SL(k3)], K); }
    dft16<1>(u);
#pragma unroll
    for (int n = 0; n < 16; ++n) bx[PI(j * 16 + n)] = u[SL(n)];
    __syncthreads();
    inv21(bx, j, TW);
}
}

__device__ __forceinline__ void p14_hyena_conv(Frame& F) {
    using namespace hy;
    lbuf bufX = (lbuf)F.lds; lbuf bufW = (lbuf)(F.lds + 69632);
    LAS float* w3s = (LAS float*)(F.lds + 139264);
    LAS float* red = w3s + 260;
    const cpx* TW = (const cpx*)(F.ws + WS_TW); const cpx* TW8 = TW + 4096;
    const float* a2T = WSP(float, WS_A2T); const float* a2R = WSP(float, WS_A2R);
    const bf16* U = WSP(bf16, WS_U); bf16* ZT = WSP(bf16, WS_ZT);
    const float* w3 = arg_in(21); const float* b3 = arg_in(22); const float* cw = arg_in(15); const float* cb = arg_in(16); const float* skip = arg_in(24);
#pragma unroll 1
    for (int d = F.vcu; d < DM; d += F.G) {
        int t = F.tid; asm volatile("" : "+v"(t));
        const int e = t >> 8, j = t & 255, n0 = 8 * t;
        const int p0 = n0 + (t >> 1);
        __syncthreads();
        if (t < 64) {
#pragma unroll
            for (int q = 0; q < 4; ++q) w3s[t * 4 + q] = w3[(size_t)t * 8192 + q * 2048 + d]; }
        if (t >= 64 && t < 68) w3s[256 + (t - 64)] = b3[(t - 64) * 2048 + d];
        __syncthreads();
        {
            float f00[8], f10[8], f01[8], f11[8];
            const float bb00 = w3s[256], bb01 = w3s[257], bb10 = w3s[258], bb11 = w3s[259];
#pragma unroll
            for (int i = 0; i < 8; ++i) { f00[i] = bb00; f01[i] = bb01; f10[i] = bb10; f11[i] = bb11; }
#pragma unroll 4
            for (int jj = 0; jj < 64; ++jj) {
                const f32x4 wq = *(const LAS f32x4*)(w3s + jj * 4);
                const f32x4 fa = *(const f32x4*)(a2T + (size_t)jj * SEQ + n0), fb = *(const f32x4*)(a2T + (size_t)jj * SEQ + n0 + 4);
                const f32x4 ra = *(const f32x4*)(a2R + (size_t)jj * SEQ + n0), rb = *(const f32x4*)(a2R + (size_t)jj * SEQ + n0 + 4);
#pragma unroll
                for (int i = 0; i < 4; ++i) { f00[i] += fa[i] * wq[0]; f10[i] += fa[i] * wq[2]; f00[4 + i] += fb[i] * wq[0]; f10[4 + i] += fb[i] * wq[2];
                    f01[i] += ra[i] * wq[1]; f11[i] += ra[i] * wq[3]; f01[4 + i] += rb[i] * wq[1]; f11[4 + i] += rb[i] * wq[3]; }
            }
            const float adel = 3.0701134573253944f + (float)d * ((15.350567286626972f - 3.0701134573253944f) / 2047.0f);
            float ss0 = 0.f, ss1 = 0.f;
#pragma unroll
            for (int i = 0; i < 8; ++i) { const int n = n0 + i; const float df = __expf(-((float)n * (1.0f / 4096.0f)) * adel), db = __expf(-((float)(4096 - n) * (1.0f / 4096.0f)) * adel);
                const float a0 = f00[i] * df, a1 = f10[i] * df;
                const float c0 = n ? f01[i] * db : 0.f, c1 = n ? f11[i] * db : 0.f;
                ss0 += a0 * a0 + c0 * c0; ss1 += a1 * a1 + c1 * c1;
                bufW[p0 + i] = (cpx){a0 + c0, a1 + c1};
                bufW[4352 + p0 + i] = cmul((cpx){a0 - c0, a1 - c1}, TW8[n]); }
            ss0 = wave_sum(ss0); ss1 = wave_sum(ss1);
            if (F.lane == 0) { red[F.wave * 2] = ss0; red[F.wave * 2 + 1] = ss1; }
        }
        __syncthreads();
        float rs0 = 0.f, rs1 = 0.f;
#pragma unroll
        for (int w = 0; w < 8; ++w) { rs0 += red[w * 2]; rs1 += red[w * 2 + 1]; }
        rs0 = (1.0f / sqrtf(rs0 + EPS)) * (1.0f / 8192.0f); rs1 = (1.0f / sqrtf(rs1 + EPS)) * (1.0f / 8192.0f);
        { lbuf bw = bufW + e * 4352; fwd12(bw, j, TW); cpx v[16];
#pragma unroll
          for (int n = 0; n < 16; ++n) v[n] = bw[PI(j * 16 + n)];
          dft16<-1>(v);
#pragma unroll
          for (int k = 0; k < 16; ++k) bw[PI(j * 16 + k)] = v[SL(k)]; }
        cpx vv[8];
#define HY_LOAD(T, dst) do { const int ch = (T) * DM + d; const float w0 = cw[ch], w1 = cw[3 * DM + ch], w2 = cw[6 * DM + ch], bs = cb[ch]; \
        _Pragma("unroll") for (int b = 0; b < 2; ++b) { const bf16* pr = U + (size_t)ch * MX + b * SEQ + n0; const v4u m = *(const v4u*)pr; \
            const float lft = t > 0 ? bf1(pr[-1]) : 0.f, rgt = t < 511 ? bf1(pr[8]) : 0.f; \
            const float p[10] = {lft, bf_lo(m.x), bf_hi(m.x), bf_lo(m.y), bf_hi(m.y), bf_lo(m.z), bf_hi(m.z), bf_lo(m.w), bf_hi(m.w), rgt}; \
            _Pragma("unroll") for (int i = 0; i < 8; ++i) { const float uu = w0 * p[i] + w1 * p[i + 1] + w2 * p[i + 2] + bs; if (b == 0) dst[i].x = uu; else dst[i].y = uu; } } } while (0)
        HY_LOAD(0, vv);
        const float sk0 = skip[d], sk1 = skip[DM + d];
#pragma unroll
        for (int i = 0; i < 8; ++i) { bufX[p0 + i] = vv[i]; bufX[4352 + p0 + i] = cmul(vv[i], TW8[n0 + i]); }
        __syncthreads();
        conv_core<0>(bufX, bufW, e, j, rs0, TW);
        { cpx x1c[8]; HY_LOAD(1, x1c);
#pragma unroll
        for (int i = 0; i < 8; ++i) { const cpx ye = bufX[p0 + i], yo = bufX[4352 + p0 + i]; const cpx y = cadd(ye, cmulc(yo, TW8[n0 + i]));
            vv[i] = (cpx){x1c[i].x * (y.x + sk0 * vv[i].x), x1c[i].y * (y.y + sk0 * vv[i].y)};
            bufX[p0 + i] = vv[i]; bufX[4352 + p0 + i] = cmul(vv[i], TW8[n0 + i]); } }
        __syncthreads();
        conv_core<1>(bufX, bufW, e, j, rs1, TW);
        cpx x2c[8]; HY_LOAD(2, x2c);
        unsigned ob0[4], ob1[4];
#pragma unroll
        for (int i = 0; i < 8; i += 2) { float z0[2], z1[2];
#pragma unroll
            for (int q = 0; q < 2; ++q) { const cpx ye = bufX[p0 + i + q], yo = bufX[4352 + p0 + i + q]; const cpx y = cadd(ye, cmulc(yo, TW8[n0 + i + q]));
                z0[q] = x2c[i + q].x * (y.x + sk1 * vv[i + q].x); z1[q] = x2c[i + q].y * (y.y + sk1 * vv[i + q].y); }
            ob0[i >> 1] = pk2(z0[0], z0[1]); ob1[i >> 1] = pk2(z1[0], z1[1]); }
        *(v4u*)(ZT + (size_t)d * MX + n0) = (v4u){ob0[0], ob0[1], ob0[2], ob0[3]};
        *(v4u*)(ZT + (size_t)d * MX + SEQ + n0) = (v4u){ob1[0], ob1[1], ob1[2], ob1[3]};
    }
    __syncthreads();
}

#ifndef MK_SINGLE
#define MK_SINGLE 0
#endif
struct Args { const float* in[30]; float* out; unsigned char* ws; int ph_lo, ph_hi; };
__global__ void __launch_bounds__(NWAVES * 64, 2) mk_fwd(Args args) {
    extern __shared__ __attribute__((aligned(16))) unsigned char lds[];
    Frame F;
    F.lds = (LAS unsigned char*)lds; F.ldsg = lds;
    F.tid = threadIdx.x; F.lane = F.tid & 63; F.wave = __builtin_amdgcn_readfirstlane(F.tid >> 6);
    F.G = gridDim.x; { const int bx = blockIdx.x; F.vcu = (F.G % 8 == 0) ? (bx % 8) * (F.G / 8) + bx / 8 : bx; }
    F.out = args.out; F.ws = args.ws;
    volatile LAS unsigned* MISC = (volatile LAS unsigned*)(F.lds + MISC_OFF);
    if (F.tid < 32) MISC[F.tid] = 0u;
    __syncthreads();
    unsigned* ctl = (unsigned*)(F.ws + WS_CTL);
    XcdBarrier bar; bar.bar = ctl + CW_BAR; bar.x = 0; bar.st = nullptr;
    if (MK_SINGLE) bar = xcd_barrier_post(ctl + CW_BAR, MISC + 8);
    const int lo = args.ph_lo, hi = args.ph_hi;
#ifndef PH_MASK
#define PH_MASK 0x1fffff
#endif
#define IN(k) (((PH_MASK >> (k)) & 1) && lo <= (k) && (k) < hi)
#define SEAM(k) do { if (MK_SINGLE && IN(k) && IN((k) + 1)) xcd_barrier(bar); } while (0)
    using namespace pg8;
    const bf16_t* Hb = WSP(bf16_t, WS_H);
    float* mod = WSP(float, WS_MOD);

    if (IN(0)) { p0_prologue(F); } SEAM(0);
    if (IN(1)) { p1_norm0(F); } SEAM(1);
    if (IN(2)) {
        Gemm g{Hb, WSP(bf16_t, WS_WIN), MT, INPAD, DM}; StaticOrder S; S.init(MT, INPAD, F.G, (int)blockIdx.x);
        EpiF32Plain E{WSP(float, WS_PROJ), INPAD};
        gemm_phase<EpiF32Plain, StaticOrder, true, true>(F.lds, g, S, E);
    } SEAM(2);
    if (IN(3)) { p3_latent(F); } SEAM(3);
    if (IN(4)) {
        { Gemm g{WSP(bf16_t, WS_CQN), WSP(bf16_t, WS_WUQ), MT, QW, QRANK}; StaticOrder S; S.init(MT, QW, F.G, (int)blockIdx.x);
          EpiQRope E{WSP(bf16_t, WS_Q), WSP(float, WS_CS)};
          gemm_phase<EpiQRope, StaticOrder, true, true>(F.lds, g, S, E); }
        __syncthreads();
        { Gemm g{WSP(bf16_t, WS_CKVN), WSP(bf16_t, WS_WUKV), MT, KVW, KVRANK}; StaticOrder S; S.init(MT, KVW, F.G, (int)blockIdx.x);
          EpiBf16Plain E{WSP(bf16_t, WS_KV), KVW, 0x7fffffff};
          gemm_phase<EpiBf16Plain, StaticOrder, true, true>(F.lds, g, S, E); }
    } SEAM(4);
    if (IN(5)) { p6_attention(F); } SEAM(5);
    if (IN(6)) {
        Gemm g{WSP(bf16_t, WS_O), WSP(bf16_t, WS_WO), MX, DM, DM}; StaticOrder S; S.init(MX, DM, F.G, (int)blockIdx.x);
        EpiResid E{arg_in(0), WSP(float, WS_X1), mod + 2 * DM, 6 * DM};
        gemm_phase<EpiResid, StaticOrder, true, true>(F.lds, g, S, E);
    } SEAM(6);
#define MOE_PHASES(layer, pb) \
    if (IN(pb)) { p8_norm_router(F, layer); } SEAM(pb); \
    if (IN((pb) + 1)) { p9_select_gather(F); } SEAM((pb) + 1); \
    if (IN((pb) + 2)) {     \
        Gemm g{WSP(bf16_t, WS_XG), WSP(bf16_t, WS_WGU) + (size_t)(layer) * NE * 2048 * DM, MROWS, 2048, DM}; MoeOrder S{F.G, (int)blockIdx.x}; \
        EpiSwiGLU E{WSP(bf16_t, WS_ACT)}; \
        gemm_phase<EpiSwiGLU, MoeOrder, true, true>(F.lds, g, S, E); \
    } SEAM((pb) + 2); \
    if (IN((pb) + 3)) {     \
        Gemm g{WSP(bf16_t, WS_ACT), WSP(bf16_t, WS_WD) + (size_t)(layer) * NE * 2048 * FFD, MROWS, 2048, FFD}; MoeOrder S{F.G, (int)blockIdx.x}; \
        EpiBf16Plain E{WSP(bf16_t, WS_Y), DM, 7}; \
        gemm_phase<EpiBf16Plain, MoeOrder, true, true>(F.lds, g, S, E); \
    } SEAM((pb) + 3);
    MOE_PHASES(0, 7)
    if (IN(11)) { p12_combine_norm<false>(F, 0); } SEAM(11);
    if (IN(12)) {
        Gemm g{WSP(bf16_t, WS_HYWIN), Hb, 3 * DM, MX, DM}; StaticOrder S; S.init(3 * DM, MX, F.G, (int)blockIdx.x);
        EpiBf16Plain E{WSP(bf16_t, WS_U), MX, 0x7fffffff};
        gemm_phase<EpiBf16Plain, StaticOrder, true, true>(F.lds, g, S, E);
    } SEAM(12);
    if (IN(13)) { p14_hyena_conv(F); } SEAM(13);
    if (IN(14)) { p15_transpose(F); } SEAM(14);
    if (IN(15)) {
        Gemm g{WSP(bf16_t, WS_Z), WSP(bf16_t, WS_HYWOUT), MX, DM, DM}; StaticOrder S; S.init(MX, DM, F.G, (int)blockIdx.x);
        EpiResid E{WSP(float, WS_X1), WSP(float, WS_X1), mod + 3 * 6 * DM + 2 * DM, 6 * DM};
        gemm_phase<EpiResid, StaticOrder, true, true>(F.lds, g, S, E);
    } SEAM(15);
    MOE_PHASES(1, 16)
    if (IN(20)) { p12_combine_norm<true>(F, 1); }
#undef MOE_PHASES
#undef IN
#undef SEAM
}

extern "C" void kernel_launch(void* const* d_in, const int* in_sizes, int n_in, void* d_out, int out_size, void* d_ws, size_t ws_size, hipStream_t stream) {
    static int grid = 0;
    if (grid == 0) {
        if (n_in != 30 || out_size != MX * DM || ws_size < WS_END) { fprintf(stderr, "kernel_launch: shape/workspace mismatch: n_in %d out %d ws %zu (need %zu)\n", n_in, out_size, ws_size, (size_t)WS_END); grid = -1; return; }
        int dev = 0, cus = 0, per_cu = 0;
        if (hipGetDevice(&dev) != hipSuccess || hipDeviceGetAttribute(&cus, hipDeviceAttributeMultiprocessorCount, dev) != hipSuccess) { grid = -1; return; }
        if (hipFuncSetAttribute((const void*)mk_fwd, hipFuncAttributeMaxDynamicSharedMemorySize, LDS_BYTES) != hipSuccess) { fprintf(stderr, "kernel_launch: hipFuncSetAttribute failed\n"); grid = -1; return; }
        if (hipOccupancyMaxActiveBlocksPerMultiprocessor(&per_cu, (const void*)mk_fwd, NWAVES * 64, LDS_BYTES) != hipSuccess || per_cu < 1) { fprintf(stderr, "kernel_launch: occupancy query says %d blocks per CU\n", per_cu); }
        (void)hipGetLastError();
        grid = cus;
    }
    if (grid < 0) return;
    if (hipMemsetAsync((char*)d_ws + WS_CTL, 0, CTL_ZERO_BYTES, stream) != hipSuccess) return;
    Args a{};
    for (int i = 0; i < 30; ++i) a.in[i] = (const float*)d_in[i];
    a.out = (float*)d_out; a.ws = (unsigned char*)d_ws;
#if MK_SINGLE
    a.ph_lo = 0; a.ph_hi = NPHASE;
    hipLaunchKernelGGL(mk_fwd, dim3(grid), dim3(NWAVES * 64), LDS_BYTES, stream, a);
#else
    for (int p = 0; p < NPHASE; ++p) { a.ph_lo = p; a.ph_hi = p + 1; hipLaunchKernelGGL(mk_fwd, dim3(grid), dim3(NWAVES * 64), LDS_BYTES, stream, a); }
#endif
    const hipError_t le = hipPeekAtLastError();
    if (le != hipSuccess) fprintf(stderr, "kernel_launch: launch failed: %s\n", hipGetErrorName(le));
}
```

Measured before the change: 2.321 ms.

## Compute Hyena filters via split-bf16 MFMA GEMM and switch to single persistent launch

The Hyena implicit-filter final projection is now a bf16 hi/lo split GEMM that runs on the matrix cores inside the projection phase. It uses a dedicated tile order that leaves some CUs free. The weight-conversion prologue is split into dense and per-layer MoE parts, weight loads use nontemporal hints, and the Hyena conv kernel is restructured with prefetched loads and on-the-fly twiddles. MK_SINGLE now defaults to 1, so the whole forward pass runs as one persistent kernel with cross-XCD barriers. Debug macros for duplicating phases and barriers are added. The workspace grows, and the split-precision emulation adds risk to accuracy.

```diff
diff --git a/kernel.hip b/kernel.hip
--- a/kernel.hip
+++ b/kernel.hip
@@ -33,9 +33,9 @@
 typedef float f32x2 __attribute__((ext_vector_type(2)));
 struct EpiF32Plain {
     static constexpr bool PERM = false, AFTER_DRAIN = false;
-    float* C; int ldc;
+    float* C; int ldc; int pn_mask;
     __device__ __forceinline__ void operator()(const f32x4 (&acc)[2][2][4][2], const Unit& u, int wr, int wc, int fr, int fq) const {
-        const int row0 = u.pm * BM + wr * 64 + fr, col0 = u.pn * BM + wc * 32 + 4 * fq;
+        const int row0 = u.pm * BM + wr * 64 + fr, col0 = (u.pn & pn_mask) * BM + wc * 32 + 4 * fq;
 #pragma unroll
         for (int ai = 0; ai < 2; ++ai)
 #pragma unroll
@@ -116,6 +116,17 @@
                 w.z = cvt_pk_bf16(silu(g1[0]) * u1[0], silu(g1[1]) * u1[1]); w.w = cvt_pk_bf16(silu(g1[2]) * u1[2], silu(g1[3]) * u1[3]);
                 *(u32x4*)(O + (size_t)(row0 + ai * HALF + m * 16) * 1024 + col0) = w; }
     }
+};
+struct HfOrder {
+    int G, c, skip;
+    __device__ __forceinline__ bool next(int i, Unit& u) const {
+        int L;
+        if (G > skip + 8) { if (c < skip) return false; L = (c - skip) + i * (G - skip); } else L = i * G + c;
+        if (L >= 512) return false;
+        const int dir = L >> 8, w = L & 255; u.pm = dir * 16 + (w & 15); u.pn = dir * 16 + (w >> 4); return true;
+    }
+    __device__ __forceinline__ void a_ready(const Unit&) const {}
+    __device__ __forceinline__ void done(const Unit&) const {}
 };
 struct MoeOrder {
     int G, c;
@@ -266,6 +277,7 @@
 __device__ __forceinline__ float bf_lo(unsigned w) { return __uint_as_float(w << 16); }
 __device__ __forceinline__ float bf_hi(unsigned w) { return __uint_as_float(w & 0xffff0000u); }
 __device__ __forceinline__ float bf1(bf16 h) { return __uint_as_float(((unsigned)h) << 16); }
+__device__ __forceinline__ int opq(int x) { asm volatile("" : "+v"(x)); return x; }
 __device__ __forceinline__ float wave_sum(float v) {
 #pragma unroll
     for (int o = 1; o < 64; o <<= 1) v += __shfl_xor(v, o);
@@ -353,11 +365,11 @@
 constexpr size_t MiB = 1u << 20;
 constexpr size_t WS_CTL = 0, CTL_ZERO_BYTES = 1 * MiB;
 constexpr size_t WS_MOD = 64 * 1024;
-constexpr size_t WS_CS = 1 * MiB, WS_A2T = 2 * MiB, WS_A2R = 3 * MiB, WS_TW = 4 * MiB  , WS_AFF = 5 * MiB  , WS_TOK = 5 * MiB + 512 * 1024  ;
+constexpr size_t WS_CS = 1 * MiB, WS_A2S = 2 * MiB  , WS_A2RS = 4 * MiB  , WS_W3S = 58 * MiB  , WS_TW = 6 * MiB  , WS_AFF = 7 * MiB  , WS_TOK = 7 * MiB + 512 * 1024  ;
 constexpr size_t WS_WIN = 8 * MiB, WS_WUQ = 12 * MiB, WS_WUKV = 15 * MiB, WS_WO = 17 * MiB, WS_HYWOUT = 25 * MiB, WS_HYWIN = 33 * MiB;
 constexpr size_t WS_WGU = 64 * MiB  , WS_WD = 320 * MiB  ;
 constexpr size_t WS_H = 448 * MiB  , WS_PROJ = 482 * MiB  , WS_CQN = 516 * MiB, WS_CKVN = 525 * MiB, WS_KROPE = 530 * MiB;
-constexpr size_t WS_Q = 532 * MiB, WS_KV = 583 * MiB, WS_O = 651 * MiB, WS_X1 = 683 * MiB  , WS_XG = 747 * MiB, WS_ACT = 811 * MiB, WS_Y = 843 * MiB, WS_END = 907 * MiB;
+constexpr size_t WS_Q = 532 * MiB, WS_KV = 583 * MiB, WS_O = 651 * MiB, WS_X1 = 683 * MiB  , WS_XG = 747 * MiB, WS_ACT = 811 * MiB, WS_Y = 843 * MiB, WS_HF = 907 * MiB  , WS_END = 1035 * MiB;
 constexpr size_t WS_U = 532 * MiB  , WS_ZT = 628 * MiB  , WS_Z = 482 * MiB  ;
 constexpr int CW_TMO = 0, CW_BAR = 4096;
 constexpr int LDS_BYTES = 155648, MISC_OFF = 153600;
@@ -365,7 +377,7 @@
 
 struct Frame {
     LAS unsigned char* lds; unsigned char* ldsg;
-    int tid, lane, wave, vcu, G;
+    int tid, wave, vcu, G;
     float* out; unsigned char* ws;
 };
 __device__ __forceinline__ const float* arg_in(int i) {
@@ -382,7 +394,7 @@
         const float* s = src + (size_t)k0 * N + c0 + (lane & 15) * 4;
         f32x4 v[16];
 #pragma unroll
-        for (int i = 0; i < 16; ++i) v[i] = *(const f32x4*)(s + (size_t)(4 * i + (lane >> 4)) * N);
+        for (int i = 0; i < 16; ++i) v[i] = __builtin_nontemporal_load((const f32x4*)(s + (size_t)(4 * i + (lane >> 4)) * N));
 #pragma unroll
         for (int i = 0; i < 16; ++i) { LAS float* d = scr + (4 * i + (lane >> 4)) * 65 + (lane & 15) * 4; d[0] = v[i][0]; d[1] = v[i][1]; d[2] = v[i][2]; d[3] = v[i][3]; }
     } else {
@@ -401,29 +413,45 @@
 }
 __device__ __forceinline__ float silu_f(float x) { return x / (1.0f + __expf(-x)); }
 
+constexpr int CI0 = 32 * 13, CI1 = 8 * 48, CI2 = 4 * 64, CI3 = 32 * 32, CI4 = 32 * 32, CI5 = 32 * 96, CI_DENSE = CI0 + CI1 + CI2 + CI3 + CI4 + CI5, CI_GU = 16 * 1024, CI_D = 16 * 512;
+__device__ __forceinline__ void convert_dense(Frame& F) {
+    const int lane = opq(F.tid) & 63;
+    const int gw = F.vcu * NWAVES + F.wave, NGW = F.G * NWAVES;
+    LAS float* scr = (LAS float*)(F.lds + F.wave * 16640);
+#pragma unroll 1
+    for (int it = gw; it < CI_DENSE; it += NGW) {
+        int r = it; const float* src; int N, c0, k0, K; bf16* dst; bool vec = true;
+        if (r < CI0) { const int kb = r / 13, nb = r % 13; src = arg_in(8); N = INDIM; c0 = nb * 64; k0 = kb * 64; K = DM; dst = WSP(bf16, WS_WIN) + (size_t)nb * 64 * DM; }
+        else if ((r -= CI0) < CI1) { const int kb = r / 48, nb = r % 48; src = arg_in(11); N = QW; c0 = nb * 64; k0 = kb * 64; K = QRANK; dst = WSP(bf16, WS_WUQ) + (size_t)nb * 64 * QRANK; vec = false; }
+        else if ((r -= CI1) < CI2) { const int kb = r / 64, nb = r % 64; src = arg_in(12); N = KVW; c0 = nb * 64; k0 = kb * 64; K = KVRANK; dst = WSP(bf16, WS_WUKV) + (size_t)nb * 64 * KVRANK; }
+        else if ((r -= CI2) < CI3) { const int kb = r / 32, nb = r % 32; src = arg_in(13); N = DM; c0 = nb * 64; k0 = kb * 64; K = DM; dst = WSP(bf16, WS_WO) + (size_t)nb * 64 * DM; }
+        else if ((r -= CI3) < CI4) { const int kb = r / 32, nb = r % 32; src = arg_in(25); N = DM; c0 = nb * 64; k0 = kb * 64; K = DM; dst = WSP(bf16, WS_HYWOUT) + (size_t)nb * 64 * DM; }
+        else { r -= CI4; const int kb = r / 96, nb = r % 96; src = arg_in(14); N = 3 * DM; c0 = nb * 64; k0 = kb * 64; K = DM; dst = WSP(bf16, WS_HYWIN) + (size_t)nb * 64 * DM; }
+        if (vec) transpose_item<true>(src, N, c0, k0, dst, K, scr, lane); else transpose_item<false>(src, N, c0, k0, dst, K, scr, lane);
+    }
+}
+__device__ __forceinline__ void convert_moe(Frame& F, int layer) {
+    const int lane = opq(F.tid) & 63;
+    const int gw = F.vcu * NWAVES + F.wave, NGW = F.G * NWAVES;
+    LAS float* scr = (LAS float*)(F.lds + F.wave * 16640);
+    __syncthreads();
+    const float* wg = arg_in(27) + (size_t)layer * NE * DM * FFD; const float* wu = arg_in(28) + (size_t)layer * NE * DM * FFD; const float* wd = arg_in(29) + (size_t)layer * NE * FFD * DM;
+    bf16* dgu = WSP(bf16, WS_WGU) + (size_t)layer * NE * 2048 * DM; bf16* dd = WSP(bf16, WS_WD) + (size_t)layer * NE * 2048 * FFD;
+#pragma unroll 1
+    for (int it = gw; it < CI_GU + CI_D; it += NGW) {
+        int r = it; const float* src; int N, c0, k0, K; bf16* dst;
+        if (r < CI_GU) { const int ex = r >> 10, q = r & 1023, kb = q >> 5, nb = q & 31;
+            src = (((nb >> 1) & 1) ? wu : wg) + (size_t)ex * DM * FFD; N = FFD; c0 = (nb >> 2) * 128 + (nb & 1) * 64; k0 = kb * 64; K = DM; dst = dgu + ((size_t)ex * 2048 + nb * 64) * DM; }
+        else { r -= CI_GU; const int ex = r >> 9, q = r & 511, kb = q >> 5, nb = q & 31;
+            src = wd + (size_t)ex * FFD * DM; N = DM; c0 = nb * 64; k0 = kb * 64; K = FFD; dst = dd + ((size_t)ex * 2048 + nb * 64) * FFD; }
+        transpose_item<true>(src, N, c0, k0, dst, K, scr, lane);
+    }
+    __syncthreads();
+}
 __device__ __forceinline__ void p0_prologue(Frame& F) {
-    const int gw = F.vcu * NWAVES + F.wave, NGW = F.G * NWAVES;
+    const int lane = opq(F.tid) & 63;
 #ifndef NO_PA
-    {
-        LAS float* scr = (LAS float*)(F.lds + F.wave * 16640);
-        constexpr int I0 = 32 * 13, I1 = 8 * 48, I2 = 4 * 64, I3 = 32 * 32, I4 = 32 * 32, I5 = 32 * 96, I6 = 32 * 1024, I7 = 32 * 512;
-        constexpr int NITEMS = I0 + I1 + I2 + I3 + I4 + I5 + I6 + I7;
-#pragma unroll 1
-        for (int it = gw; it < NITEMS; it += NGW) {
-            int r = it; const float* src; int N, c0, k0, K; bf16* dst; bool vec = true;
-            if (r < I0) { const int kb = r / 13, nb = r % 13; src = arg_in(8); N = INDIM; c0 = nb * 64; k0 = kb * 64; K = DM; dst = WSP(bf16, WS_WIN) + (size_t)nb * 64 * DM; }
-            else if ((r -= I0) < I1) { const int kb = r / 48, nb = r % 48; src = arg_in(11); N = QW; c0 = nb * 64; k0 = kb * 64; K = QRANK; dst = WSP(bf16, WS_WUQ) + (size_t)nb * 64 * QRANK; vec = false; }
-            else if ((r -= I1) < I2) { const int kb = r / 64, nb = r % 64; src = arg_in(12); N = KVW; c0 = nb * 64; k0 = kb * 64; K = KVRANK; dst = WSP(bf16, WS_WUKV) + (size_t)nb * 64 * KVRANK; }
-            else if ((r -= I2) < I3) { const int kb = r / 32, nb = r % 32; src = arg_in(13); N = DM; c0 = nb * 64; k0 = kb * 64; K = DM; dst = WSP(bf16, WS_WO) + (size_t)nb * 64 * DM; }
-            else if ((r -= I3) < I4) { const int kb = r / 32, nb = r % 32; src = arg_in(25); N = DM; c0 = nb * 64; k0 = kb * 64; K = DM; dst = WSP(bf16, WS_HYWOUT) + (size_t)nb * 64 * DM; }
-            else if ((r -= I4) < I5) { const int kb = r / 96, nb = r % 96; src = arg_in(14); N = 3 * DM; c0 = nb * 64; k0 = kb * 64; K = DM; dst = WSP(bf16, WS_HYWIN) + (size_t)nb * 64 * DM; }
-            else if ((r -= I5) < I6) { const int le = r >> 10, q = r & 1023, kb = q >> 5, nb = q & 31;
-                src = (((nb >> 1) & 1) ? arg_in(28) : arg_in(27)) + (size_t)le * DM * FFD; N = FFD; c0 = (nb >> 2) * 128 + (nb & 1) * 64; k0 = kb * 64; K = DM; dst = WSP(bf16, WS_WGU) + ((size_t)le * 2048 + nb * 64) * DM; }
-            else { r -= I6; const int le = r >> 9, q = r & 511, kb = q >> 5, nb = q & 31;
-                src = arg_in(29) + (size_t)le * FFD * DM; N = DM; c0 = nb * 64; k0 = kb * 64; K = FFD; dst = WSP(bf16, WS_WD) + ((size_t)le * 2048 + nb * 64) * FFD; }
-            if (vec) transpose_item<true>(src, N, c0, k0, dst, K, scr, F.lane); else transpose_item<false>(src, N, c0, k0, dst, K, scr, F.lane);
-        }
-    }
+    convert_dense(F);
 #endif
     __syncthreads();
 #ifndef NO_PB
@@ -459,7 +487,7 @@
     {
         LAS float* h1s = (LAS float*)F.lds;
         const float* w1 = arg_in(17); const float* b1 = arg_in(18); const float* w2 = arg_in(19); const float* b2 = arg_in(20); const float* fr = arg_in(23);
-        float* a2T = WSP(float, WS_A2T); float* a2R = WSP(float, WS_A2R);
+        bf16* a2s = WSP(bf16, WS_A2S); bf16* a2rs = WSP(bf16, WS_A2RS);
         const int lp = F.tid >> 6, j = F.tid & 63;
         for (int un = F.vcu; un < SEQ / 8; un += F.G) {
             const int l = un * 8 + lp;
@@ -476,8 +504,20 @@
 #pragma unroll 8
             for (int i = 0; i < 64; ++i) p2 += h1s[lp * 64 + i] * w2[i * 64 + j];
             const float a = sinf(f * p2);
-            a2T[(size_t)j * SEQ + l] = a;
-            if (l >= 1) a2R[(size_t)j * SEQ + (SEQ - l)] = a; else a2R[(size_t)j * SEQ] = 0.f;
+            const unsigned hi = pk2(a, 0.f) & 0xffffu; const unsigned lo = pk2(a - bf_lo(hi), 0.f) & 0xffffu;
+            bf16* r0 = a2s + (size_t)l * 256; r0[j] = (bf16)hi; r0[64 + j] = (bf16)hi; r0[128 + j] = (bf16)lo; r0[192 + j] = 0;
+            bf16* r1 = a2rs + (size_t)((SEQ - l) & (SEQ - 1)) * 256;
+            if (l >= 1) { r1[j] = (bf16)hi; r1[64 + j] = (bf16)hi; r1[128 + j] = (bf16)lo; r1[192 + j] = 0; } else { r1[j] = 0; r1[64 + j] = 0; r1[128 + j] = 0; r1[192 + j] = 0; }
+        }
+        const float* w3 = arg_in(21); bf16* w3s = WSP(bf16, WS_W3S);
+        for (int r = F.vcu * 512 + F.tid; r < 8192; r += F.G * 512) {
+            const int dir = r >> 12, o = (r >> 11) & 1, d = r & 2047; const float* src = w3 + o * 4096 + dir * 2048 + d; bf16* dst = w3s + (size_t)r * 256;
+#pragma unroll 4
+            for (int j8 = 0; j8 < 8; ++j8) { unsigned h[8], lw[8];
+#pragma unroll
+                for (int q = 0; q < 8; ++q) { const float v = src[(size_t)(j8 * 8 + q) * 8192]; h[q] = pk2(v, 0.f) & 0xffffu; lw[q] = pk2(v - bf_lo(h[q]), 0.f) & 0xffffu; }
+                const v4u H = {h[0] | (h[1] << 16), h[2] | (h[3] << 16), h[4] | (h[5] << 16), h[6] | (h[7] << 16)}, Lw = {lw[0] | (lw[1] << 16), lw[2] | (lw[3] << 16), lw[4] | (lw[5] << 16), lw[6] | (lw[7] << 16)};
+                *(v4u*)(dst + j8 * 8) = H; *(v4u*)(dst + 64 + j8 * 8) = Lw; *(v4u*)(dst + 128 + j8 * 8) = H; *(v4u*)(dst + 192 + j8 * 8) = (v4u){0u, 0u, 0u, 0u}; }
         }
     }
 #endif
@@ -498,6 +538,7 @@
         const f32x4 y = v[j] * rstd * g4 * (1.0f + sc) + sh; v2u o; o.x = pk2(y[0], y[1]); o.y = pk2(y[2], y[3]); *(v2u*)(orow + c) = o; }
 }
 __device__ __forceinline__ void p1_norm0(Frame& F) {
+    const int lane = opq(F.tid) & 63;
     const int gw = F.vcu * NWAVES + F.wave, NGW = F.G * NWAVES;
     const float* mod = WSP(float, WS_MOD); bf16* H = WSP(bf16, WS_H); const float* xin = arg_in(0); const float* cin = arg_in(2); const float* ng = arg_in(6);
     for (int row = gw; row < MT; row += NGW) {
@@ -506,32 +547,34 @@
         const float* mr = mod + (size_t)(lat ? b : 2) * 6 * DM;
         f32x4 v[8]; float s = 0.f;
 #pragma unroll
-        for (int j = 0; j < 8; ++j) { v[j] = *(const f32x4*)(xr + 4 * (64 * j + F.lane)); s += (v[j][0] * v[j][0] + v[j][1] * v[j][1]) + (v[j][2] * v[j][2] + v[j][3] * v[j][3]); }
+        for (int j = 0; j < 8; ++j) { v[j] = *(const f32x4*)(xr + 4 * (64 * j + lane)); s += (v[j][0] * v[j][0] + v[j][1] * v[j][1]) + (v[j][2] * v[j][2] + v[j][3] * v[j][3]); }
         const float rstd = 1.0f / sqrtf(wave_sum(s) * (1.0f / DM) + EPS);
-        norm_store(v, rstd, ng, mr, mr + DM, H + (size_t)row * DM, F.lane);
+        norm_store(v, rstd, ng, mr, mr + DM, H + (size_t)row * DM, lane);
     }
 }
 __device__ __forceinline__ void p3_latent(Frame& F) {
+    const int lane = opq(F.tid) & 63;
     const int gw = F.vcu * NWAVES + F.wave, NGW = F.G * NWAVES;
     const float* proj = WSP(float, WS_PROJ); bf16* cqn = WSP(bf16, WS_CQN); bf16* ckvn = WSP(bf16, WS_CKVN); bf16* kro = WSP(bf16, WS_KROPE); const f32x2* cs = WSP(f32x2, WS_CS);
     const float* gq = arg_in(9); const float* gkv = arg_in(10);
     for (int row = gw; row < MT; row += NGW) {
         const float* pr = proj + (size_t)row * INPAD; const int l = row % LT;
-        const f32x4 q0 = *(const f32x4*)(pr + 4 * F.lane), q1 = *(const f32x4*)(pr + 256 + 4 * F.lane), kv = *(const f32x4*)(pr + 512 + 4 * F.lane);
+        const f32x4 q0 = *(const f32x4*)(pr + 4 * lane), q1 = *(const f32x4*)(pr + 256 + 4 * lane), kv = *(const f32x4*)(pr + 512 + 4 * lane);
         float sq = (q0[0] * q0[0] + q0[1] * q0[1]) + (q0[2] * q0[2] + q0[3] * q0[3]) + (q1[0] * q1[0] + q1[1] * q1[1]) + (q1[2] * q1[2] + q1[3] * q1[3]);
         float sk = (kv[0] * kv[0] + kv[1] * kv[1]) + (kv[2] * kv[2] + kv[3] * kv[3]);
         const float rq = 1.0f / sqrtf(wave_sum(sq) * (1.0f / QRANK) + EPS), rk = 1.0f / sqrtf(wave_sum(sk) * (1.0f / KVRANK) + EPS);
-        { const f32x4 g0 = *(const f32x4*)(gq + 4 * F.lane), g1 = *(const f32x4*)(gq + 256 + 4 * F.lane), g2 = *(const f32x4*)(gkv + 4 * F.lane);
+        { const f32x4 g0 = *(const f32x4*)(gq + 4 * lane), g1 = *(const f32x4*)(gq + 256 + 4 * lane), g2 = *(const f32x4*)(gkv + 4 * lane);
           const f32x4 y0 = q0 * rq * g0, y1 = q1 * rq * g1, y2 = kv * rk * g2;
-          v2u o; o.x = pk2(y0[0], y0[1]); o.y = pk2(y0[2], y0[3]); *(v2u*)(cqn + (size_t)row * QRANK + 4 * F.lane) = o;
-          o.x = pk2(y1[0], y1[1]); o.y = pk2(y1[2], y1[3]); *(v2u*)(cqn + (size_t)row * QRANK + 256 + 4 * F.lane) = o;
-          o.x = pk2(y2[0], y2[1]); o.y = pk2(y2[2], y2[3]); *(v2u*)(ckvn + (size_t)row * KVRANK + 4 * F.lane) = o; }
-        if (F.lane < 32) { const float x1 = pr[768 + F.lane], x2 = pr[800 + F.lane]; float o1 = x1, o2 = x2;
-            if (l < SEQ) { const f32x2 c = cs[(size_t)l * 32 + F.lane]; o1 = x1 * c.x - x2 * c.y; o2 = x2 * c.x + x1 * c.y; }
-            ((unsigned*)(kro + (size_t)row * 64))[F.lane] = pk2(o1, o2); }
+          v2u o; o.x = pk2(y0[0], y0[1]); o.y = pk2(y0[2], y0[3]); *(v2u*)(cqn + (size_t)row * QRANK + 4 * lane) = o;
+          o.x = pk2(y1[0], y1[1]); o.y = pk2(y1[2], y1[3]); *(v2u*)(cqn + (size_t)row * QRANK + 256 + 4 * lane) = o;
+          o.x = pk2(y2[0], y2[1]); o.y = pk2(y2[2], y2[3]); *(v2u*)(ckvn + (size_t)row * KVRANK + 4 * lane) = o; }
+        if (lane < 32) { const float x1 = pr[768 + lane], x2 = pr[800 + lane]; float o1 = x1, o2 = x2;
+            if (l < SEQ) { const f32x2 c = cs[(size_t)l * 32 + lane]; o1 = x1 * c.x - x2 * c.y; o2 = x2 * c.x + x1 * c.y; }
+            ((unsigned*)(kro + (size_t)row * 64))[lane] = pk2(o1, o2); }
     }
 }
 __device__ __forceinline__ void p8_norm_router(Frame& F, int layer) {
+    const int lane = opq(F.tid) & 63;
     const int gw = F.vcu * NWAVES + F.wave, NGW = F.G * NWAVES;
     const float* X = WSP(float, WS_X1); bf16* H = WSP(bf16, WS_H); float* aff = WSP(float, WS_AFF);
     const float* mod = WSP(float, WS_MOD) + (size_t)layer * 3 * 6 * DM; const float* g = arg_in(6) + (size_t)(layer * 2 + 1) * DM;
@@ -544,11 +587,11 @@
         const int b = row >> 12, t = row & 4095; const float* xr = X + (size_t)row * DM; const float* shift = mod + (size_t)b * 6 * DM + 3 * DM; const float* scale = shift + DM;
         f32x4 v[8]; float s = 0.f;
 #pragma unroll
-        for (int j = 0; j < 8; ++j) { v[j] = *(const f32x4*)(xr + 4 * (64 * j + F.lane)); s += (v[j][0] * v[j][0] + v[j][1] * v[j][1]) + (v[j][2] * v[j][2] + v[j][3] * v[j][3]); }
+        for (int j = 0; j < 8; ++j) { v[j] = *(const f32x4*)(xr + 4 * (64 * j + lane)); s += (v[j][0] * v[j][0] + v[j][1] * v[j][1]) + (v[j][2] * v[j][2] + v[j][3] * v[j][3]); }
         const float rstd = 1.0f / sqrtf(wave_sum(s) * (1.0f / DM) + EPS);
         f32x4 lg[4] = {{0.f, 0.f, 0.f, 0.f}, {0.f, 0.f, 0.f, 0.f}, {0.f, 0.f, 0.f, 0.f}, {0.f, 0.f, 0.f, 0.f}};
 #pragma unroll
-        for (int j = 0; j < 8; ++j) { const int c = 4 * (64 * j + F.lane); const f32x4 g4 = *(const f32x4*)(g + c), sh = *(const f32x4*)(shift + c), sc = *(const f32x4*)(scale + c);
+        for (int j = 0; j < 8; ++j) { const int c = 4 * (64 * j + lane); const f32x4 g4 = *(const f32x4*)(g + c), sh = *(const f32x4*)(shift + c), sc = *(const f32x4*)(scale + c);
             const f32x4 y = v[j] * rstd * g4 * (1.0f + sc) + sh; v2u o; o.x = pk2(y[0], y[1]); o.y = pk2(y[2], y[3]); *(v2u*)(H + (size_t)row * DM + c) = o;
             const LAS float* wp = wr + c * 16 + (c >> 2) * 4;
 #pragma unroll
@@ -566,12 +609,13 @@
         for (int e = 0; e < 16; ++e) { lv[e] = __expf(lv[e] - mx); den += lv[e]; }
         float mine = 0.f;
 #pragma unroll
-        for (int e = 0; e < 16; ++e) mine = (F.lane == e) ? lv[e] : mine;
-        if (F.lane < 16) aff[((size_t)b * NE + F.lane) * SEQ + t] = mine / den;
+        for (int e = 0; e < 16; ++e) mine = (lane == e) ? lv[e] : mine;
+        if (lane < 16) aff[((size_t)b * NE + lane) * SEQ + t] = mine / den;
     }
     __syncthreads();
 }
 __device__ __forceinline__ void p9_select_gather(Frame& F) {
+    const int lane = opq(F.tid) & 63;
     const float* aff = WSP(float, WS_AFF); int* tok = WSP(int, WS_TOK); const bf16* H = WSP(bf16, WS_H); bf16* XG = WSP(bf16, WS_XG);
     LAS int* red = (LAS int*)F.lds;
     LAS int* sel = (LAS int*)(F.lds + 256);
@@ -588,7 +632,7 @@
             for (int i = 0; i < 8; ++i) c += (key[i] >= cand) ? 1 : 0;
             c = wave_sum_i(c);
             LAS int* slot = red + (bit & 1) * 8;
-            if (F.lane == 0) slot[F.wave] = c;
+            if (lane == 0) slot[F.wave] = c;
             __syncthreads();
             int tot = 0;
 #pragma unroll
@@ -600,9 +644,9 @@
         for (int i = 0; i < 8; ++i) { cgt += (key[i] > prefix) ? 1 : 0; ceq += (key[i] == prefix) ? 1 : 0; }
         int pk = (ceq << 16) | cgt, inc = pk;
 #pragma unroll
-        for (int o = 1; o < 64; o <<= 1) { const int y = __shfl_up(inc, o); if (F.lane >= o) inc += y; }
+        for (int o = 1; o < 64; o <<= 1) { const int y = __shfl_up(inc, o); if (lane >= o) inc += y; }
         __syncthreads();
-        if (F.lane == 63) red[16 + F.wave] = inc;
+        if (lane == 63) red[16 + F.wave] = inc;
         __syncthreads();
         int wpre = 0, total = 0;
 #pragma unroll
@@ -621,13 +665,14 @@
         __syncthreads();
 #pragma unroll
         for (int i = 0; i < 8; ++i) { const int sl = part * 64 + F.wave * 8 + i; const int t = sel[sl];
-            const v4u* src = (const v4u*)(H + ((size_t)b * SEQ + t) * DM) + F.lane; v4u* dst = (v4u*)(XG + ((size_t)e * 1024 + b * CAP + sl) * DM) + F.lane;
+            const v4u* src = (const v4u*)(H + ((size_t)b * SEQ + t) * DM) + lane; v4u* dst = (v4u*)(XG + ((size_t)e * 1024 + b * CAP + sl) * DM) + lane;
             const v4u r0 = src[0], r1 = src[64], r2 = src[128], r3 = src[192]; dst[0] = r0; dst[64] = r1; dst[128] = r2; dst[192] = r3; }
         __syncthreads();
     }
 }
 template <bool FINAL>
 __device__ __forceinline__ void p12_combine_norm(Frame& F, int layer) {
+    const int lane = opq(F.tid) & 63;
     const int gw = F.vcu * NWAVES + F.wave, NGW = F.G * NWAVES;
     float* X = WSP(float, WS_X1); bf16* H = WSP(bf16, WS_H); const float* aff = WSP(float, WS_AFF); const int* tok = WSP(int, WS_TOK); const bf16* Y = WSP(bf16, WS_Y);
     const float* modl = WSP(float, WS_MOD) + (size_t)layer * 3 * 6 * DM; const float* gfin = FINAL ? arg_in(7) : arg_in(6) + (size_t)((layer + 1) * 2) * DM;
@@ -635,41 +680,42 @@
         const int b = row >> 12, t = row & 4095; float* xr = X + (size_t)row * DM; const float* g5 = modl + (size_t)b * 6 * DM + 5 * DM;
         f32x4 v[8], acc[8];
 #pragma unroll
-        for (int j = 0; j < 8; ++j) { v[j] = *(const f32x4*)(xr + 4 * (64 * j + F.lane)); acc[j] = (f32x4){0.f, 0.f, 0.f, 0.f}; }
+        for (int j = 0; j < 8; ++j) { v[j] = *(const f32x4*)(xr + 4 * (64 * j + lane)); acc[j] = (f32x4){0.f, 0.f, 0.f, 0.f}; }
         int sv = -1; float av = 0.f;
-        if (F.lane < 16) { sv = tok[((size_t)b * NE + F.lane) * SEQ + t]; av = aff[((size_t)b * NE + F.lane) * SEQ + t]; }
+        if (lane < 16) { sv = tok[((size_t)b * NE + lane) * SEQ + t]; av = aff[((size_t)b * NE + lane) * SEQ + t]; }
 #pragma unroll
         for (int e = 0; e < 16; ++e) { const int s = __builtin_amdgcn_readlane(sv, e); const float a = __builtin_bit_cast(float, __builtin_amdgcn_readlane(__builtin_bit_cast(int, av), e));
             if (s >= 0) { const bf16* yr = Y + ((size_t)e * 1024 + b * CAP + s) * DM;
 #pragma unroll
-                for (int j = 0; j < 8; ++j) { const v2u w = *(const v2u*)(yr + 4 * (64 * j + F.lane)); acc[j] += a * (f32x4){bf_lo(w.x), bf_hi(w.x), bf_lo(w.y), bf_hi(w.y)}; } } }
+                for (int j = 0; j < 8; ++j) { const v2u w = *(const v2u*)(yr + 4 * (64 * j + lane)); acc[j] += a * (f32x4){bf_lo(w.x), bf_hi(w.x), bf_lo(w.y), bf_hi(w.y)}; } } }
         float s2 = 0.f;
 #pragma unroll
-        for (int j = 0; j < 8; ++j) { const f32x4 g4 = *(const f32x4*)(g5 + 4 * (64 * j + F.lane)); v[j] += g4 * acc[j]; s2 += (v[j][0] * v[j][0] + v[j][1] * v[j][1]) + (v[j][2] * v[j][2] + v[j][3] * v[j][3]); }
+        for (int j = 0; j < 8; ++j) { const f32x4 g4 = *(const f32x4*)(g5 + 4 * (64 * j + lane)); v[j] += g4 * acc[j]; s2 += (v[j][0] * v[j][0] + v[j][1] * v[j][1]) + (v[j][2] * v[j][2] + v[j][3] * v[j][3]); }
         const float rstd = 1.0f / sqrtf(wave_sum(s2) * (1.0f / DM) + EPS);
         if constexpr (FINAL) {
 #pragma unroll
-            for (int j = 0; j < 8; ++j) { const int c = 4 * (64 * j + F.lane); *(f32x4*)(F.out + (size_t)row * DM + c) = v[j] * rstd * *(const f32x4*)(gfin + c); }
+            for (int j = 0; j < 8; ++j) { const int c = 4 * (64 * j + lane); *(f32x4*)(F.out + (size_t)row * DM + c) = v[j] * rstd * *(const f32x4*)(gfin + c); }
         } else {
 #pragma unroll
-            for (int j = 0; j < 8; ++j) *(f32x4*)(xr + 4 * (64 * j + F.lane)) = v[j];
+            for (int j = 0; j < 8; ++j) *(f32x4*)(xr + 4 * (64 * j + lane)) = v[j];
             const float* m1 = WSP(float, WS_MOD) + (size_t)(layer + 1) * 3 * 6 * DM + (size_t)b * 6 * DM;
-            norm_store(v, rstd, gfin, m1, m1 + DM, H + (size_t)row * DM, F.lane);
+            norm_store(v, rstd, gfin, m1, m1 + DM, H + (size_t)row * DM, lane);
         }
     }
 }
 __device__ __forceinline__ void p15_transpose(Frame& F) {
+    const int lane = opq(F.tid) & 63;
     const int gw = F.vcu * NWAVES + F.wave, NGW = F.G * NWAVES;
     const bf16* ZT = WSP(bf16, WS_ZT); bf16* Z = WSP(bf16, WS_Z);
     LAS bf16* scr = (LAS bf16*)(F.lds + F.wave * 8704);
     for (int tl = gw; tl < (DM / 64) * (MX / 64); tl += NGW) {
         const int dt = tl & 31, tt = tl >> 5;
 #pragma unroll
-        for (int i = 0; i < 8; ++i) { const int d = 8 * i + (F.lane >> 3); const v4u w = *(const v4u*)(ZT + (size_t)(dt * 64 + d) * MX + tt * 64 + (F.lane & 7) * 8);
-            LAS bf16* p = scr + d * 68 + (F.lane & 7) * 8; *(LAS v2u*)p = (v2u){w.x, w.y}; *(LAS v2u*)(p + 4) = (v2u){w.z, w.w}; }
+        for (int i = 0; i < 8; ++i) { const int d = 8 * i + (lane >> 3); const v4u w = *(const v4u*)(ZT + (size_t)(dt * 64 + d) * MX + tt * 64 + (lane & 7) * 8);
+            LAS bf16* p = scr + d * 68 + (lane & 7) * 8; *(LAS v2u*)p = (v2u){w.x, w.y}; *(LAS v2u*)(p + 4) = (v2u){w.z, w.w}; }
         LDS_WAIT(); asm volatile("" ::: "memory");
 #pragma unroll
-        for (int i = 0; i < 8; ++i) { const int tk = 8 * i + (F.lane >> 3), d0 = (F.lane & 7) * 8; unsigned short h[8];
+        for (int i = 0; i < 8; ++i) { const int tk = 8 * i + (lane >> 3), d0 = (lane & 7) * 8; unsigned short h[8];
 #pragma unroll
             for (int q = 0; q < 8; ++q) h[q] = scr[(d0 + q) * 68 + tk];
             v4u o; o.x = h[0] | ((unsigned)h[1] << 16); o.y = h[2] | ((unsigned)h[3] << 16); o.z = h[4] | ((unsigned)h[5] << 16); o.w = h[6] | ((unsigned)h[7] << 16);
@@ -871,159 +917,175 @@
 __device__ __forceinline__ constexpr int SL(int k) { return 4 * (k & 3) + (k >> 2); }
 __device__ __forceinline__ int PI(int i) { return i + (i >> 4); }
 typedef LAS cpx* lbuf;
-__device__ __forceinline__ void fwd12(lbuf buf, int j, const cpx* __restrict__ TW) {
-    cpx v[16]; asm volatile("" : "+v"(j));
-#pragma unroll
-    for (int n = 0; n < 16; ++n) v[n] = buf[PI(n * 256 + j)];
+typedef const LAS cpx* ltab;
+__device__ __forceinline__ cpx tw_lookup(ltab T, int m) { return cmul(T[64 + (m >> 6)], T[m & 63]); }
+__device__ __forceinline__ void tw_powers(cpx b, cpx (&p)[16]) {
+    p[0] = (cpx){1.f, 0.f}; p[1] = b; p[2] = cmul(b, b); p[3] = cmul(p[2], b); p[4] = cmul(p[2], p[2]); p[5] = cmul(p[4], b); p[6] = cmul(p[4], p[2]); p[7] = cmul(p[4], p[3]); p[8] = cmul(p[4], p[4]);
+    p[9] = cmul(p[8], b); p[10] = cmul(p[8], p[2]); p[11] = cmul(p[8], p[3]); p[12] = cmul(p[8], p[4]); p[13] = cmul(p[8], p[5]); p[14] = cmul(p[8], p[6]); p[15] = cmul(p[8], p[7]);
+}
+struct Addr { int a1, a2, a3; };
+__device__ __forceinline__ void fwd12(lbuf buf, Addr A, const cpx (&pw1)[16], cpx b2) {
+    cpx v[16], pw2[16];
+    { lbuf b = buf + A.a1;
+#pragma unroll
+      for (int n = 0; n < 16; ++n) v[n] = b[n * 272];
+      dft16<-1>(v);
+#pragma unroll
+      for (int k = 0; k < 16; ++k) b[k * 272] = k ? cmul(v[SL(k)], pw1[k]) : v[SL(k)]; }
+    __syncthreads();
+    { lbuf b = buf + A.a2;
+#pragma unroll
+      for (int n = 0; n < 16; ++n) v[n] = b[n * 17];
+      tw_powers(b2, pw2);
+      dft16<-1>(v);
+#pragma unroll
+      for (int k = 0; k < 16; ++k) b[k * 17] = k ? cmul(v[SL(k)], pw2[k]) : v[SL(k)]; }
+    __syncthreads();
+}
+__device__ __forceinline__ void inv21(lbuf buf, Addr A, const cpx (&pw1)[16], cpx b2) {
+    cpx v[16], pw2[16];
+    { lbuf b = buf + A.a2; tw_powers(b2, pw2);
+#pragma unroll
+      for (int k = 0; k < 16; ++k) { const cpx x = b[k * 17]; v[k] = k ? cmulc(x, pw2[k]) : x; }
+      dft16<1>(v);
+#pragma unroll
+      for (int n = 0; n < 16; ++n) b[n * 17] = v[SL(n)]; }
+    __syncthreads();
+    { lbuf b = buf + A.a1;
+#pragma unroll
+      for (int k = 0; k < 16; ++k) { const cpx x = b[k * 272]; v[k] = k ? cmulc(x, pw1[k]) : x; }
+      dft16<1>(v);
+#pragma unroll
+      for (int n = 0; n < 16; ++n) b[n * 272] = v[SL(n)]; }
+    __syncthreads();
+}
+template <int ORDER> __device__ __forceinline__ void conv_core(lbuf bx, lbuf bw, Addr A, int ap, bool special, float scale, const cpx (&pw1)[16], cpx b2) {
+    fwd12(bx, A, pw1, b2);
+    cpx v[16], u[16];
+    { lbuf b = bx + A.a3;
+#pragma unroll
+      for (int n = 0; n < 16; ++n) v[n] = b[n]; }
     dft16<-1>(v);
-#pragma unroll
-    for (int k = 0; k < 16; ++k) buf[PI(k * 256 + j)] = k ? cmul(v[SL(k)], TW[(j * k) & 4095]) : v[SL(k)];
-    __syncthreads(); asm volatile("" : "+v"(j));
-    const int k1 = j >> 4, n3 = j & 15;
-#pragma unroll
-    for (int n = 0; n < 16; ++n) v[n] = buf[PI(k1 * 256 + n * 16 + n3)];
-    dft16<-1>(v);
-#pragma unroll
-    for (int k = 0; k < 16; ++k) buf[PI(k1 * 256 + k * 16 + n3)] = k ? cmul(v[SL(k)], TW[(16 * n3 * k) & 4095]) : v[SL(k)];
-    __syncthreads();
-}
-__device__ __forceinline__ void inv21(lbuf buf, int j, const cpx* __restrict__ TW) {
-    cpx v[16]; asm volatile("" : "+v"(j));
-    const int k1 = j >> 4, n3 = j & 15;
-#pragma unroll
-    for (int k = 0; k < 16; ++k) { const cpx x = buf[PI(k1 * 256 + k * 16 + n3)]; v[k] = k ? cmulc(x, TW[(16 * n3 * k) & 4095]) : x; }
-    dft16<1>(v);
-#pragma unroll
-    for (int n = 0; n < 16; ++n) buf[PI(k1 * 256 + n * 16 + n3)] = v[SL(n)];
-    __syncthreads(); asm volatile("" : "+v"(j));
-#pragma unroll
-    for (int k = 0; k < 16; ++k) { const cpx x = buf[PI(k * 256 + j)]; v[k] = k ? cmulc(x, TW[(j * k) & 4095]) : x; }
-    dft16<1>(v);
-#pragma unroll
-    for (int n = 0; n < 16; ++n) buf[PI(n * 256 + j)] = v[SL(n)];
-    __syncthreads();
-}
-template <int ORDER> __device__ __forceinline__ void conv_core(lbuf bufX, lbuf bufW, int e, int j, float scale, const cpx* __restrict__ TW) {
-    lbuf bx = bufX + e * 4352; lbuf bw = bufW + e * 4352;
-    fwd12(bx, j, TW);
-    cpx v[16], u[16]; asm volatile("" : "+v"(j));
-#pragma unroll
-    for (int n = 0; n < 16; ++n) v[n] = bx[PI(j * 16 + n)];
-    dft16<-1>(v);
-    const int k1 = j >> 4, k2 = j & 15; const float hs = 0.5f * scale;
-#pragma unroll
-    for (int k3 = 0; k3 < 16; ++k3) { const int k = k1 + 16 * k2 + 256 * k3; const int kp = e ? 4095 - k : ((4096 - k) & 4095);
-        const int posp = (kp & 15) * 256 + ((kp >> 4) & 15) * 16 + (kp >> 8);
-        const cpx wf = bw[PI(j * 16 + k3)], wp = bw[PI(posp)];
+    const float hs = 0.5f * scale;
+    { lbuf bo = bw + A.a3; lbuf bp = bw + ap;
+#pragma unroll
+      for (int k3 = 0; k3 < 16; ++k3) {
+        const cpx wf = bo[k3]; const cpx wp = (k3 == 0) ? bw[special ? ap - 1 : ap + 15] : bp[15 - k3];
         const cpx K = ORDER == 0 ? (cpx){(wf.x + wp.x) * hs, (wf.y - wp.y) * hs} : (cpx){(wf.y + wp.y) * hs, -(wf.x - wp.x) * hs};
-        u[k3] = cmul(v[SL(k3)], K); }
+        u[k3] = cmul(v[SL(k3)], K); } }
     dft16<1>(u);
-#pragma unroll
-    for (int n = 0; n < 16; ++n) bx[PI(j * 16 + n)] = u[SL(n)];
-    __syncthreads();
-    inv21(bx, j, TW);
+    { lbuf b = bx + A.a3;
+#pragma unroll
+      for (int n = 0; n < 16; ++n) b[n] = u[SL(n)]; }
+    __syncthreads();
+    inv21(bx, A, pw1, b2);
 }
 }
 
 __device__ __forceinline__ void p14_hyena_conv(Frame& F) {
+    const int lane = opq(F.tid) & 63;
     using namespace hy;
     lbuf bufX = (lbuf)F.lds; lbuf bufW = (lbuf)(F.lds + 69632);
-    LAS float* w3s = (LAS float*)(F.lds + 139264);
-    LAS float* red = w3s + 260;
-    const cpx* TW = (const cpx*)(F.ws + WS_TW); const cpx* TW8 = TW + 4096;
-    const float* a2T = WSP(float, WS_A2T); const float* a2R = WSP(float, WS_A2R);
+    LAS float* red = (LAS float*)(F.lds + 139264);
+    LAS cpx* tab = (LAS cpx*)(F.lds + 139264 + 64);
+    const float* HF = WSP(float, WS_HF);
     const bf16* U = WSP(bf16, WS_U); bf16* ZT = WSP(bf16, WS_ZT);
-    const float* w3 = arg_in(21); const float* b3 = arg_in(22); const float* cw = arg_in(15); const float* cb = arg_in(16); const float* skip = arg_in(24);
+    const float* b3 = arg_in(22); const float* cw = arg_in(15); const float* cb = arg_in(16); const float* skip = arg_in(24);
+    __syncthreads();
+    if (F.tid < 256) { const f32x2* twg = WSP(f32x2, WS_TW); const int q = F.tid >> 6, i = F.tid & 63; tab[F.tid] = twg[(q >> 1) * 4096 + ((q & 1) ? 64 * i : i)]; }
+    __syncthreads();
+    const int t0_ = F.tid, e = t0_ >> 8, j = t0_ & 255;
+    cpx pw1[16];
+    tw_powers(tw_lookup(tab, j), pw1); const cpx b2 = tw_lookup(tab, 16 * (j & 15));
+    Addr A; A.a1 = j + (j >> 4); A.a2 = (j >> 4) * 272 + (j & 15); A.a3 = j * 17;
+    const int k1 = j >> 4, k2 = j & 15; const bool special = (e == 0 && j == 0);
+    const int ap = e ? (15 - k1) * 272 + (15 - k2) * 17 : (k1 ? (16 - k1) * 272 + (15 - k2) * 17 : (k2 ? (16 - k2) * 17 : 1));
+    lbuf bx = bufX + e * 4352; lbuf bw = bufW + e * 4352;
+#define HY_ISSUE(T, raw) do { const int ch = (T) * DM + d; \
+        _Pragma("unroll") for (int b = 0; b < 2; ++b) { const bf16* pr = U + (size_t)ch * MX + b * SEQ + n0; raw.m[b] = *(const v4u*)pr; raw.l[b] = t > 0 ? pr[-1] : (bf16)0; raw.r[b] = t < 511 ? pr[8] : (bf16)0; } } while (0)
+#define HY_CONV(T, raw, dst) do { const int ch = (T) * DM + d; const float w0 = cw[ch], w1 = cw[3 * DM + ch], w2 = cw[6 * DM + ch], bs = cb[ch]; \
+        _Pragma("unroll") for (int b = 0; b < 2; ++b) { const v4u m = raw.m[b]; \
+            const float p[10] = {bf1(raw.l[b]), bf_lo(m.x), bf_hi(m.x), bf_lo(m.y), bf_hi(m.y), bf_lo(m.z), bf_hi(m.z), bf_lo(m.w), bf_hi(m.w), bf1(raw.r[b])}; \
+            _Pragma("unroll") for (int i = 0; i < 8; ++i) { const float uu = w0 * p[i] + w1 * p[i + 1] + w2 * p[i + 2] + bs; if (b == 0) dst[i].x = uu; else dst[i].y = uu; } } } while (0)
+    struct Raw { v4u m[2]; bf16 l[2], r[2]; };
+#define HY_TW8() cpx tw8[8]; { const cpx th = tab[192 + (t >> 3)]; _Pragma("unroll") for (int i = 0; i < 8; ++i) tw8[i] = cmul(th, tab[128 + 8 * (t & 7) + i]); }
 #pragma unroll 1
     for (int d = F.vcu; d < DM; d += F.G) {
         int t = F.tid; asm volatile("" : "+v"(t));
-        const int e = t >> 8, j = t & 255, n0 = 8 * t;
-        const int p0 = n0 + (t >> 1);
-        __syncthreads();
-        if (t < 64) {
-#pragma unroll
-            for (int q = 0; q < 4; ++q) w3s[t * 4 + q] = w3[(size_t)t * 8192 + q * 2048 + d]; }
-        if (t >= 64 && t < 68) w3s[256 + (t - 64)] = b3[(t - 64) * 2048 + d];
+        const int n0 = 8 * t, p0 = n0 + (t >> 1);
+        Raw rv, r1; HY_ISSUE(0, rv); HY_ISSUE(1, r1);
         __syncthreads();
         {
-            float f00[8], f10[8], f01[8], f11[8];
-            const float bb00 = w3s[256], bb01 = w3s[257], bb10 = w3s[258], bb11 = w3s[259];
-#pragma unroll
-            for (int i = 0; i < 8; ++i) { f00[i] = bb00; f01[i] = bb01; f10[i] = bb10; f11[i] = bb11; }
-#pragma unroll 4
-            for (int jj = 0; jj < 64; ++jj) {
-                const f32x4 wq = *(const LAS f32x4*)(w3s + jj * 4);
-                const f32x4 fa = *(const f32x4*)(a2T + (size_t)jj * SEQ + n0), fb = *(const f32x4*)(a2T + (size_t)jj * SEQ + n0 + 4);
-                const f32x4 ra = *(const f32x4*)(a2R + (size_t)jj * SEQ + n0), rb = *(const f32x4*)(a2R + (size_t)jj * SEQ + n0 + 4);
-#pragma unroll
-                for (int i = 0; i < 4; ++i) { f00[i] += fa[i] * wq[0]; f10[i] += fa[i] * wq[2]; f00[4 + i] += fb[i] * wq[0]; f10[4 + i] += fb[i] * wq[2];
-                    f01[i] += ra[i] * wq[1]; f11[i] += ra[i] * wq[3]; f01[4 + i] += rb[i] * wq[1]; f11[4 + i] += rb[i] * wq[3]; }
-            }
+            const float* h00 = HF + (size_t)d * SEQ + n0; const float* h10 = h00 + (size_t)2048 * SEQ; const float* h01 = h00 + (size_t)4096 * SEQ; const float* h11 = h01 + (size_t)2048 * SEQ;
+            const f32x4 a00 = *(const f32x4*)h00, b00 = *(const f32x4*)(h00 + 4), a10 = *(const f32x4*)h10, b10 = *(const f32x4*)(h10 + 4);
+            const f32x4 a01 = *(const f32x4*)h01, b01 = *(const f32x4*)(h01 + 4), a11 = *(const f32x4*)h11, b11 = *(const f32x4*)(h11 + 4);
+            const float bb00 = b3[d], bb01 = b3[2048 + d], bb10 = b3[4096 + d], bb11 = b3[6144 + d];
             const float adel = 3.0701134573253944f + (float)d * ((15.350567286626972f - 3.0701134573253944f) / 2047.0f);
-            float ss0 = 0.f, ss1 = 0.f;
+            float ss0 = 0.f, ss1 = 0.f; HY_TW8();
 #pragma unroll
             for (int i = 0; i < 8; ++i) { const int n = n0 + i; const float df = __expf(-((float)n * (1.0f / 4096.0f)) * adel), db = __expf(-((float)(4096 - n) * (1.0f / 4096.0f)) * adel);
-                const float a0 = f00[i] * df, a1 = f10[i] * df;
-                const float c0 = n ? f01[i] * db : 0.f, c1 = n ? f11[i] * db : 0.f;
+                const float f00 = (i < 4 ? a00[i & 3] : b00[i & 3]) + bb00, f10 = (i < 4 ? a10[i & 3] : b10[i & 3]) + bb10, f01 = (i < 4 ? a01[i & 3] : b01[i & 3]) + bb01, f11 = (i < 4 ? a11[i & 3] : b11[i & 3]) + bb11;
+                const float a0 = f00 * df, a1 = f10 * df;
+                const float c0 = n ? f01 * db : 0.f, c1 = n ? f11 * db : 0.f;
                 ss0 += a0 * a0 + c0 * c0; ss1 += a1 * a1 + c1 * c1;
                 bufW[p0 + i] = (cpx){a0 + c0, a1 + c1};
-                bufW[4352 + p0 + i] = cmul((cpx){a0 - c0, a1 - c1}, TW8[n]); }
+                bufW[4352 + p0 + i] = cmul((cpx){a0 - c0, a1 - c1}, tw8[i]); }
             ss0 = wave_sum(ss0); ss1 = wave_sum(ss1);
-            if (F.lane == 0) { red[F.wave * 2] = ss0; red[F.wave * 2 + 1] = ss1; }
+            if (lane == 0) { red[F.wave * 2] = ss0; red[F.wave * 2 + 1] = ss1; }
         }
         __syncthreads();
         float rs0 = 0.f, rs1 = 0.f;
 #pragma unroll
         for (int w = 0; w < 8; ++w) { rs0 += red[w * 2]; rs1 += red[w * 2 + 1]; }
         rs0 = (1.0f / sqrtf(rs0 + EPS)) * (1.0f / 8192.0f); rs1 = (1.0f / sqrtf(rs1 + EPS)) * (1.0f / 8192.0f);
-        { lbuf bw = bufW + e * 4352; fwd12(bw, j, TW); cpx v[16];
-#pragma unroll
-          for (int n = 0; n < 16; ++n) v[n] = bw[PI(j * 16 + n)];
+        { fwd12(bw, A, pw1, b2); cpx v[16]; lbuf b = bw + A.a3;
+#pragma unroll
+          for (int n = 0; n < 16; ++n) v[n] = b[n];
           dft16<-1>(v);
 #pragma unroll
-          for (int k = 0; k < 16; ++k) bw[PI(j * 16 + k)] = v[SL(k)]; }
+          for (int k = 0; k < 16; ++k) b[k] = v[SL(k)]; }
         cpx vv[8];
-#define HY_LOAD(T, dst) do { const int ch = (T) * DM + d; const float w0 = cw[ch], w1 = cw[3 * DM + ch], w2 = cw[6 * DM + ch], bs = cb[ch]; \
-        _Pragma("unroll") for (int b = 0; b < 2; ++b) { const bf16* pr = U + (size_t)ch * MX + b * SEQ + n0; const v4u m = *(const v4u*)pr; \
-            const float lft = t > 0 ? bf1(pr[-1]) : 0.f, rgt = t < 511 ? bf1(pr[8]) : 0.f; \
-            const float p[10] = {lft, bf_lo(m.x), bf_hi(m.x), bf_lo(m.y), bf_hi(m.y), bf_lo(m.z), bf_hi(m.z), bf_lo(m.w), bf_hi(m.w), rgt}; \
-            _Pragma("unroll") for (int i = 0; i < 8; ++i) { const float uu = w0 * p[i] + w1 * p[i + 1] + w2 * p[i + 2] + bs; if (b == 0) dst[i].x = uu; else dst[i].y = uu; } } } while (0)
-        HY_LOAD(0, vv);
+        HY_CONV(0, rv, vv);
         const float sk0 = skip[d], sk1 = skip[DM + d];
-#pragma unroll
-        for (int i = 0; i < 8; ++i) { bufX[p0 + i] = vv[i]; bufX[4352 + p0 + i] = cmul(vv[i], TW8[n0 + i]); }
+        { HY_TW8();
+#pragma unroll
+        for (int i = 0; i < 8; ++i) { bufX[p0 + i] = vv[i]; bufX[4352 + p0 + i] = cmul(vv[i], tw8[i]); } }
         __syncthreads();
-        conv_core<0>(bufX, bufW, e, j, rs0, TW);
-        { cpx x1c[8]; HY_LOAD(1, x1c);
-#pragma unroll
-        for (int i = 0; i < 8; ++i) { const cpx ye = bufX[p0 + i], yo = bufX[4352 + p0 + i]; const cpx y = cadd(ye, cmulc(yo, TW8[n0 + i]));
+        conv_core<0>(bx, bw, A, ap, special, rs0, pw1, b2);
+        Raw r2; HY_ISSUE(2, r2);
+        { cpx x1c[8]; HY_CONV(1, r1, x1c); HY_TW8();
+#pragma unroll
+        for (int i = 0; i < 8; ++i) { const cpx ye = bufX[p0 + i], yo = bufX[4352 + p0 + i]; const cpx y = cadd(ye, cmulc(yo, tw8[i]));
             vv[i] = (cpx){x1c[i].x * (y.x + sk0 * vv[i].x), x1c[i].y * (y.y + sk0 * vv[i].y)};
-            bufX[p0 + i] = vv[i]; bufX[4352 + p0 + i] = cmul(vv[i], TW8[n0 + i]); } }
+            bufX[p0 + i] = vv[i]; bufX[4352 + p0 + i] = cmul(vv[i], tw8[i]); } }
         __syncthreads();
-        conv_core<1>(bufX, bufW, e, j, rs1, TW);
-        cpx x2c[8]; HY_LOAD(2, x2c);
+        conv_core<1>(bx, bw, A, ap, special, rs1, pw1, b2);
+        cpx x2c[8]; HY_CONV(2, r2, x2c); HY_TW8();
         unsigned ob0[4], ob1[4];
 #pragma unroll
         for (int i = 0; i < 8; i += 2) { float z0[2], z1[2];
 #pragma unroll
-            for (int q = 0; q < 2; ++q) { const cpx ye = bufX[p0 + i + q], yo = bufX[4352 + p0 + i + q]; const cpx y = cadd(ye, cmulc(yo, TW8[n0 + i + q]));
+            for (int q = 0; q < 2; ++q) { const cpx ye = bufX[p0 + i + q], yo = bufX[4352 + p0 + i + q]; const cpx y = cadd(ye, cmulc(yo, tw8[i + q]));
                 z0[q] = x2c[i + q].x * (y.x + sk1 * vv[i + q].x); z1[q] = x2c[i + q].y * (y.y + sk1 * vv[i + q].y); }
             ob0[i >> 1] = pk2(z0[0], z0[1]); ob1[i >> 1] = pk2(z1[0], z1[1]); }
         *(v4u*)(ZT + (size_t)d * MX + n0) = (v4u){ob0[0], ob0[1], ob0[2], ob0[3]};
         *(v4u*)(ZT + (size_t)d * MX + SEQ + n0) = (v4u){ob1[0], ob1[1], ob1[2], ob1[3]};
     }
     __syncthreads();
+#undef HY_ISSUE
+#undef HY_CONV
+#undef HY_TW8
 }
 
 #ifndef MK_SINGLE
-#define MK_SINGLE 0
+#define MK_SINGLE 1
 #endif
 struct Args { const float* in[30]; float* out; unsigned char* ws; int ph_lo, ph_hi; };
 __global__ void __launch_bounds__(NWAVES * 64, 2) mk_fwd(Args args) {
     extern __shared__ __attribute__((aligned(16))) unsigned char lds[];
     Frame F;
     F.lds = (LAS unsigned char*)lds; F.ldsg = lds;
-    F.tid = threadIdx.x; F.lane = F.tid & 63; F.wave = __builtin_amdgcn_readfirstlane(F.tid >> 6);
+    F.tid = threadIdx.x; F.wave = __builtin_amdgcn_readfirstlane(F.tid >> 6);
     F.G = gridDim.x; { const int bx = blockIdx.x; F.vcu = (F.G % 8 == 0) ? (bx % 8) * (F.G / 8) + bx / 8 : bx; }
     F.out = args.out; F.ws = args.ws;
     volatile LAS unsigned* MISC = (volatile LAS unsigned*)(F.lds + MISC_OFF);
@@ -1036,21 +1098,34 @@
 #ifndef PH_MASK
 #define PH_MASK 0x1fffff
 #endif
+#ifndef PROBE_DUP
+#define PROBE_DUP 0
+#endif
 #define IN(k) (((PH_MASK >> (k)) & 1) && lo <= (k) && (k) < hi)
-#define SEAM(k) do { if (MK_SINGLE && IN(k) && IN((k) + 1)) xcd_barrier(bar); } while (0)
+#define REP(k) for (int rep_ = 0; rep_ < (((PROBE_DUP >> (k)) & 1) ? 2 : 1); ++rep_)
+#ifndef PROBE_XBAR
+#define PROBE_XBAR 0
+#endif
+#define SEAM(k) do { if (MK_SINGLE && IN(k) && IN((k) + 1)) { xcd_barrier(bar); if (PROBE_XBAR) xcd_barrier(bar); } } while (0)
     using namespace pg8;
     const bf16_t* Hb = WSP(bf16_t, WS_H);
     float* mod = WSP(float, WS_MOD);
 
-    if (IN(0)) { p0_prologue(F); } SEAM(0);
-    if (IN(1)) { p1_norm0(F); } SEAM(1);
-    if (IN(2)) {
+    if (IN(0)) REP(0) { p0_prologue(F); convert_moe(F, 0); convert_moe(F, 1); } SEAM(0);
+    if (IN(1)) REP(1) { p1_norm0(F); } SEAM(1);
+    if (IN(2)) REP(2) {
         Gemm g{Hb, WSP(bf16_t, WS_WIN), MT, INPAD, DM}; StaticOrder S; S.init(MT, INPAD, F.G, (int)blockIdx.x);
-        EpiF32Plain E{WSP(float, WS_PROJ), INPAD};
+        EpiF32Plain E{WSP(float, WS_PROJ), INPAD, 0x7fffffff};
         gemm_phase<EpiF32Plain, StaticOrder, true, true>(F.lds, g, S, E);
+        {
+            __syncthreads();
+            Gemm g2{WSP(bf16_t, WS_W3S), WSP(bf16_t, WS_A2S), 8192, 4096, 256}; HfOrder S2{F.G, (int)blockIdx.x, 136};
+            EpiF32Plain E2{WSP(float, WS_HF), 4096, 15};
+            gemm_phase<EpiF32Plain, HfOrder, true, true>(F.lds, g2, S2, E2);
+        }
     } SEAM(2);
-    if (IN(3)) { p3_latent(F); } SEAM(3);
-    if (IN(4)) {
+    if (IN(3)) REP(3) { p3_latent(F); } SEAM(3);
+    if (IN(4)) REP(4) {
         { Gemm g{WSP(bf16_t, WS_CQN), WSP(bf16_t, WS_WUQ), MT, QW, QRANK}; StaticOrder S; S.init(MT, QW, F.G, (int)blockIdx.x);
           EpiQRope E{WSP(bf16_t, WS_Q), WSP(float, WS_CS)};
           gemm_phase<EpiQRope, StaticOrder, true, true>(F.lds, g, S, E); }
@@ -1059,41 +1134,41 @@
           EpiBf16Plain E{WSP(bf16_t, WS_KV), KVW, 0x7fffffff};
           gemm_phase<EpiBf16Plain, StaticOrder, true, true>(F.lds, g, S, E); }
     } SEAM(4);
-    if (IN(5)) { p6_attention(F); } SEAM(5);
-    if (IN(6)) {
+    if (IN(5)) REP(5) { p6_attention(F); } SEAM(5);
+    if (IN(6)) REP(6) {
         Gemm g{WSP(bf16_t, WS_O), WSP(bf16_t, WS_WO), MX, DM, DM}; StaticOrder S; S.init(MX, DM, F.G, (int)blockIdx.x);
         EpiResid E{arg_in(0), WSP(float, WS_X1), mod + 2 * DM, 6 * DM};
         gemm_phase<EpiResid, StaticOrder, true, true>(F.lds, g, S, E);
     } SEAM(6);
 #define MOE_PHASES(layer, pb) \
-    if (IN(pb)) { p8_norm_router(F, layer); } SEAM(pb); \
-    if (IN((pb) + 1)) { p9_select_gather(F); } SEAM((pb) + 1); \
-    if (IN((pb) + 2)) {     \
+    if (IN(pb)) REP(pb) { p8_norm_router(F, layer); } SEAM(pb); \
+    if (IN((pb) + 1)) REP((pb) + 1) { p9_select_gather(F); } SEAM((pb) + 1); \
+    if (IN((pb) + 2)) REP((pb) + 2) {     \
         Gemm g{WSP(bf16_t, WS_XG), WSP(bf16_t, WS_WGU) + (size_t)(layer) * NE * 2048 * DM, MROWS, 2048, DM}; MoeOrder S{F.G, (int)blockIdx.x}; \
         EpiSwiGLU E{WSP(bf16_t, WS_ACT)}; \
         gemm_phase<EpiSwiGLU, MoeOrder, true, true>(F.lds, g, S, E); \
     } SEAM((pb) + 2); \
-    if (IN((pb) + 3)) {     \
+    if (IN((pb) + 3)) REP((pb) + 3) {     \
         Gemm g{WSP(bf16_t, WS_ACT), WSP(bf16_t, WS_WD) + (size_t)(layer) * NE * 2048 * FFD, MROWS, 2048, FFD}; MoeOrder S{F.G, (int)blockIdx.x}; \
         EpiBf16Plain E{WSP(bf16_t, WS_Y), DM, 7}; \
         gemm_phase<EpiBf16Plain, MoeOrder, true, true>(F.lds, g, S, E); \
     } SEAM((pb) + 3);
     MOE_PHASES(0, 7)
-    if (IN(11)) { p12_combine_norm<false>(F, 0); } SEAM(11);
-    if (IN(12)) {
+    if (IN(11)) REP(11) { p12_combine_norm<false>(F, 0); } SEAM(11);
+    if (IN(12)) REP(12) {
         Gemm g{WSP(bf16_t, WS_HYWIN), Hb, 3 * DM, MX, DM}; StaticOrder S; S.init(3 * DM, MX, F.G, (int)blockIdx.x);
         EpiBf16Plain E{WSP(bf16_t, WS_U), MX, 0x7fffffff};
         gemm_phase<EpiBf16Plain, StaticOrder, true, true>(F.lds, g, S, E);
     } SEAM(12);
-    if (IN(13)) { p14_hyena_conv(F); } SEAM(13);
-    if (IN(14)) { p15_transpose(F); } SEAM(14);
-    if (IN(15)) {
+    if (IN(13)) REP(13) { p14_hyena_conv(F); } SEAM(13);
+    if (IN(14)) REP(14) { p15_transpose(F); } SEAM(14);
+    if (IN(15)) REP(15) {
         Gemm g{WSP(bf16_t, WS_Z), WSP(bf16_t, WS_HYWOUT), MX, DM, DM}; StaticOrder S; S.init(MX, DM, F.G, (int)blockIdx.x);
         EpiResid E{WSP(float, WS_X1), WSP(float, WS_X1), mod + 3 * 6 * DM + 2 * DM, 6 * DM};
         gemm_phase<EpiResid, StaticOrder, true, true>(F.lds, g, S, E);
     } SEAM(15);
     MOE_PHASES(1, 16)
-    if (IN(20)) { p12_combine_norm<true>(F, 1); }
+    if (IN(20)) REP(20) { p12_combine_norm<true>(F, 1); }
 #undef MOE_PHASES
 #undef IN
 #undef SEAM
```

New measurement: 2.104 ms. 1.1x faster.
